# Kernel optimization log

Hardware: AMD Instinct MI355X
Metric: run time of the kernel (lower is better)

The kernel has to match this reference:

```python
"""Hybrid decoder trunk: DEPTH layers of one parallel-branch mixer sub-layer plus a final RMSNorm.

Each layer: xn = RMSNorm(x); one combined input projection xn @ w_in is partitioned among
  A) native sparse attention (8 heads, 2 kv groups): compressed-block, gathered top-k selected-block
     and sliding-window (512) branches, each with its own K/V, merged by per-head sigmoid gates,
  B) sliding-window GQA (window 128, 4 q heads / 2 kv heads) with learned per-head attention sinks,
  C) RWKV-7 time mixing (4 heads of 64) with data-dependent decay and vector-valued state update,
  plus one SiLU gate path per branch and 3*D_MODEL merge-gate logits.
Each branch output is multiplied by SiLU(its gate path), projected to D_MODEL, weighted by a
per-channel sigmoid gate, summed, passed through one output projection and added to x.
Input x: (BATCH, SEQ, D_MODEL) float32. Output: (BATCH, SEQ, D_MODEL).
"""
import jax, jax.numpy as jnp
from jax import lax

D_MODEL = 1024
BATCH = 8
SEQ = 2048
DEPTH = 2

HEAD_DIM = 64
NSA_HEADS = 8
NSA_KV_GROUPS = 2
NSA_WIDTH = NSA_HEADS * HEAD_DIM
CMP_STRIDE = 16
CMP_BLOCK = 2 * CMP_STRIDE
CMP_HIDDEN = 128
SLC_BLOCK = 64
SLC_TOPN = 16
NSA_WINDOW = 512
SLC_QUERY_BLOCK = 64
SWA_HEADS = 4
SWA_KV_HEADS = 2
SWA_WIDTH = SWA_HEADS * HEAD_DIM
SWA_WINDOW = 128
RWKV_HEADS = 4
RWKV_WIDTH = RWKV_HEADS * HEAD_DIM
DECAY_LORA = 64
ICLR_LORA = 64
VRES_LORA = 32
RWKV_SHIFT_WIDTH = 3 * RWKV_WIDTH + DECAY_LORA + ICLR_LORA

N_BRANCHES = 3
QUERY_BLOCK = 128
NORM_EPS = 1e-6
GN_EPS = 64e-5
NEG_INF = -1e30
FORCE = 1e9
F32 = jnp.float32

IN_SEGMENTS = (
    ("a_q", NSA_WIDTH),
    ("a_kv_cmp", 2 * NSA_KV_GROUPS * HEAD_DIM),
    ("a_kv_slc", 2 * NSA_KV_GROUPS * HEAD_DIM),
    ("a_kv_win", 2 * NSA_KV_GROUPS * HEAD_DIM),
    ("a_gate", 3 * NSA_HEADS),
    ("a_z", NSA_WIDTH),
    ("b_q", SWA_WIDTH),
    ("b_kv", 2 * SWA_KV_HEADS * HEAD_DIM),
    ("b_z", SWA_WIDTH),
    ("c_shift", RWKV_SHIFT_WIDTH),
    ("c_z", RWKV_WIDTH),
    ("merge", N_BRANCHES * D_MODEL),
)
N_IN = sum(size for _, size in IN_SEGMENTS)


def rms_norm(x, g):
    xf = x.astype(F32)
    y = xf * lax.rsqrt(jnp.mean(xf * xf, axis=-1, keepdims=True) + NORM_EPS)
    return (y * g.astype(F32)).astype(x.dtype)


def split_columns(h):
    out = {}
    off = 0
    for name, size in IN_SEGMENTS:
        out[name] = h[..., off:off + size]
        off += size
    return out


def masked_softmax(s, valid, sink=None):
    """float32 softmax over the last axis restricted to `valid`; optional sink logit joins the
    denominator only. Rows with no valid entry return zeros."""
    s = jnp.where(valid, s, NEG_INF)
    m = jnp.max(s, axis=-1, keepdims=True)
    if sink is not None:
        m = jnp.maximum(m, sink)
    p = jnp.where(valid, jnp.exp(s - m), 0.0)
    denom = jnp.sum(p, axis=-1, keepdims=True)
    if sink is not None:
        denom = denom + jnp.exp(sink - m)
    denom = jnp.where(denom > 0, denom, 1.0)
    return p / denom


def banded_attention(q, k, v, window, sink=None):
    """Causal sliding-window attention in 128-query banded blocks.
    q: (B,T,G,Hg,dh); k,v: (B,T,G,dh); sink: (G,Hg) or None. Query t sees keys t-window < s <= t."""
    b, t, g, hg, dh = q.shape
    nb = t // QUERY_BLOCK
    span = window + QUERY_BLOCK
    pad = ((0, 0), (window, 0), (0, 0), (0, 0))
    kp = jnp.pad(k, pad)
    vp = jnp.pad(v, pad)
    scale = dh ** -0.5
    sink_b = None if sink is None else sink.astype(F32)[None, :, :, None, None]

    def block(i):
        start = i * QUERY_BLOCK
        qb = lax.dynamic_slice_in_dim(q, start, QUERY_BLOCK, axis=1)
        kb = lax.dynamic_slice_in_dim(kp, start, span, axis=1)
        vb = lax.dynamic_slice_in_dim(vp, start, span, axis=1)
        s = jnp.einsum('bqghd,bkgd->bghqk', qb, kb, preferred_element_type=F32) * scale
        tpos = start + jnp.arange(QUERY_BLOCK)
        kpos = start - window + jnp.arange(span)
        rel = tpos[:, None] - kpos[None, :]
        valid = (rel >= 0) & (rel < window) & (kpos[None, :] >= 0)
        p = masked_softmax(s, valid, sink_b)
        return jnp.einsum('bghqk,bkgd->bqghd', p, vb.astype(F32)).astype(q.dtype)

    out = lax.map(block, jnp.arange(nb))
    return jnp.moveaxis(out, 0, 1).reshape(b, t, g, hg, dh)


def nsa_attention(q, kv_cmp, kv_slc, kv_win, gate_logits, pe_k, w1_k, w2_k, pe_v, w1_v, w2_v):
    """Native sparse attention. q: (B,T,NSA_WIDTH); kv_*: (B,T,2*G*dh); gate_logits: (B,T,3*H)."""
    b, t, _ = q.shape
    g, hg, dh = NSA_KV_GROUPS, NSA_HEADS // NSA_KV_GROUPS, HEAD_DIM
    q = q.reshape(b, t, g, hg, dh)
    scale = dh ** -0.5

    def kv_split(kv):
        kv = kv.reshape(b, t, 2, g, dh)
        return kv[:, :, 0], kv[:, :, 1]

    k_c, v_c = kv_split(kv_cmp)
    k_s, v_s = kv_split(kv_slc)
    k_w, v_w = kv_split(kv_win)

    n_cmp = t // CMP_STRIDE - 1

    def compress(z, pe, w1, w2):
        c = z.reshape(b, t // CMP_STRIDE, CMP_STRIDE, g, dh)
        blocks = jnp.concatenate([c[:, :-1], c[:, 1:]], axis=2) + pe[None, None, :, None, :]
        flat = jnp.moveaxis(blocks, 3, 2).reshape(b, n_cmp, g, CMP_BLOCK * dh)
        return jax.nn.silu(flat @ w1) @ w2

    kc = compress(k_c, pe_k, w1_k, w2_k)
    vc = compress(v_c, pe_v, w1_v, w2_v)
    s = jnp.einsum('btghd,bngd->bghtn', q, kc, preferred_element_type=F32) * scale
    tpos = jnp.arange(t)
    cmp_end = jnp.arange(n_cmp) * CMP_STRIDE + CMP_BLOCK - 1
    valid_c = cmp_end[None, :] <= tpos[:, None]
    p_cmp = masked_softmax(s, valid_c)
    o_cmp = jnp.einsum('bghtn,bngd->btghd', p_cmp, vc.astype(F32)).astype(q.dtype)

    n_slc = t // SLC_BLOCK
    n_sel = min(SLC_TOPN, n_slc)
    ci = jnp.arange(n_cmp)[:, None] * CMP_STRIDE
    sj = jnp.arange(n_slc)[None, :] * SLC_BLOCK
    overlap = ((ci < sj + SLC_BLOCK) & (ci + CMP_BLOCK > sj)).astype(F32)
    imp = jnp.einsum('bghtn,nj->bgtj', p_cmp, overlap)
    blk = jnp.arange(n_slc)[None, :]
    cur = (tpos // SLC_BLOCK)[:, None]
    forced = (blk == 0) | (blk == cur) | (blk == cur - 1)
    score = jnp.where(forced, FORCE, jnp.where(blk <= cur, imp, -FORCE))
    _, idx = lax.top_k(score, n_sel)

    ks = jnp.moveaxis(k_s.reshape(b, n_slc, SLC_BLOCK, g, dh), 3, 1)
    vs = jnp.moveaxis(v_s.reshape(b, n_slc, SLC_BLOCK, g, dh), 3, 1)
    nqb = t // SLC_QUERY_BLOCK
    q_blocks = jnp.moveaxis(q.reshape(b, nqb, SLC_QUERY_BLOCK, g, hg, dh), 1, 0)
    idx_blocks = jnp.moveaxis(idx.reshape(b, g, nqb, SLC_QUERY_BLOCK, n_sel), 2, 0)
    starts = jnp.arange(nqb) * SLC_QUERY_BLOCK
    bi = jnp.arange(b)[:, None, None, None]
    gi = jnp.arange(g)[None, :, None, None]

    def sel_block(args):
        qb, ib, start = args
        kg = ks[bi, gi, ib]
        vg = vs[bi, gi, ib]
        sc = jnp.einsum('bqghd,bgqnkd->bghqnk', qb, kg, preferred_element_type=F32) * scale
        kpos = ib[..., None] * SLC_BLOCK + jnp.arange(SLC_BLOCK)
        qpos = start + jnp.arange(SLC_QUERY_BLOCK)
        valid = (kpos <= qpos[None, None, :, None, None])[:, :, None]
        sc = sc.reshape(b, g, hg, SLC_QUERY_BLOCK, n_sel * SLC_BLOCK)
        valid = valid.reshape(b, g, 1, SLC_QUERY_BLOCK, n_sel * SLC_BLOCK)
        p = masked_softmax(sc, valid).reshape(b, g, hg, SLC_QUERY_BLOCK, n_sel, SLC_BLOCK)
        return jnp.einsum('bghqnk,bgqnkd->bqghd', p, vg.astype(F32)).astype(qb.dtype)

    o_slc = lax.map(sel_block, (q_blocks, idx_blocks, starts))
    o_slc = jnp.moveaxis(o_slc, 0, 1).reshape(b, t, g, hg, dh)

    o_win = banded_attention(q, k_w, v_w, NSA_WINDOW)

    gates = jax.nn.sigmoid(gate_logits.reshape(b, t, 3, g, hg))[..., None]
    o = gates[:, :, 0] * o_cmp + gates[:, :, 1] * o_slc + gates[:, :, 2] * o_win
    return o.reshape(b, t, NSA_WIDTH)


def swa_sink_attention(q, kv, sinks):
    b, t, _ = q.shape
    g, hg = SWA_KV_HEADS, SWA_HEADS // SWA_KV_HEADS
    q = q.reshape(b, t, g, hg, HEAD_DIM)
    kv = kv.reshape(b, t, 2, g, HEAD_DIM)
    o = banded_attention(q, kv[:, :, 0], kv[:, :, 1], SWA_WINDOW, sinks.reshape(g, hg))
    return o.reshape(b, t, SWA_WIDTH)


def token_shift(z, mu):
    prev = jnp.pad(z, ((0, 0), (1, 0), (0, 0)))[:, :-1]
    return z + (prev - z) * mu


def rwkv7_step(state, inp):
    r, w, k, v, a, bb = inp
    sa = jnp.einsum('bhvk,bhk->bhv', state, a)
    state = state * w[:, :, None, :] + sa[..., None] * bb[:, :, None, :] + v[..., None] * k[:, :, None, :]
    return state, jnp.einsum('bhvk,bhk->bhv', state, r)


def rwkv7_time_mix(feat, v_first, mu, w0, w2, a0, a2, k_k, k_a, r_k, ln_w, ln_b, v_res):
    """feat: (B,T,RWKV_SHIFT_WIDTH) projected r|k|v|decay-lora|iclr-lora features."""
    b, t, _ = feat.shape
    h, n, c = RWKV_HEADS, HEAD_DIM, RWKV_WIDTH
    xs = token_shift(feat, mu)
    r = xs[..., :c]
    k = xs[..., c:2 * c]
    v = xs[..., 2 * c:3 * c]
    wd = xs[..., 3 * c:3 * c + DECAY_LORA]
    ad = xs[..., 3 * c + DECAY_LORA:]
    w = -jax.nn.softplus(-(w0 + jnp.tanh(wd) @ w2)) - 0.5
    decay = jnp.exp(-jnp.exp(w.astype(F32)))
    if v_res is None:
        v_first = v
    else:
        v0, v1, v2 = v_res
        v = v + (v_first - v) * jax.nn.sigmoid(v0 + (v @ v1) @ v2)
    a = jax.nn.sigmoid(a0 + ad @ a2)
    kk = (k * k_k).reshape(b, t, h, n).astype(F32)
    kk = kk / jnp.maximum(jnp.sqrt(jnp.sum(kk * kk, axis=-1, keepdims=True)), 1e-12)
    k = k * (1.0 + (a - 1.0) * k_a)

    def heads(z):
        return z.reshape(b, t, h, n).astype(F32)

    r_h, k_h, v_h, a_h, w_h = heads(r), heads(k), heads(v), heads(a), heads(decay)
    seq_in = tuple(jnp.moveaxis(z, 1, 0) for z in (r_h, w_h, k_h, v_h, -kk, kk * a_h))
    state0 = jnp.zeros((b, h, n, n), F32)
    _, ys = lax.scan(rwkv7_step, state0, seq_in)
    y = jnp.moveaxis(ys, 0, 1)
    mean = jnp.mean(y, axis=-1, keepdims=True)
    var = jnp.mean(jnp.square(y - mean), axis=-1, keepdims=True)
    y = (y - mean) * lax.rsqrt(var + GN_EPS) * ln_w.astype(F32).reshape(h, n) + ln_b.astype(F32).reshape(h, n)
    y = y + jnp.sum(r_h * k_h * r_k.astype(F32), axis=-1, keepdims=True) * v_h
    return y.reshape(b, t, c).astype(feat.dtype), v_first


def setup_inputs(seed: int = 0) -> dict:
    key = jax.random.key(seed)
    keys = iter(jax.random.split(key, 40))
    L = DEPTH
    C = RWKV_WIDTH

    def nrm(shape, scale):
        return jax.random.normal(next(keys), shape, F32) * scale

    return {
        "x": nrm((BATCH, SEQ, D_MODEL), 1.0),
        "norm_g": 1.0 + nrm((L, D_MODEL), 0.02),
        "w_in": nrm((L, D_MODEL, N_IN), D_MODEL ** -0.5),
        "b_merge": nrm((L, N_BRANCHES, D_MODEL), 0.02),
        "cmp_pe_k": nrm((L, CMP_BLOCK, HEAD_DIM), 0.1),
        "cmp_w1_k": nrm((L, CMP_BLOCK * HEAD_DIM, CMP_HIDDEN), (CMP_BLOCK * HEAD_DIM) ** -0.5),
        "cmp_w2_k": nrm((L, CMP_HIDDEN, HEAD_DIM), CMP_HIDDEN ** -0.5),
        "cmp_pe_v": nrm((L, CMP_BLOCK, HEAD_DIM), 0.1),
        "cmp_w1_v": nrm((L, CMP_BLOCK * HEAD_DIM, CMP_HIDDEN), (CMP_BLOCK * HEAD_DIM) ** -0.5),
        "cmp_w2_v": nrm((L, CMP_HIDDEN, HEAD_DIM), CMP_HIDDEN ** -0.5),
        "swa_sinks": nrm((L, SWA_HEADS), 0.5),
        "rwkv_mu": jax.random.uniform(next(keys), (L, RWKV_SHIFT_WIDTH), F32),
        "rwkv_w0": jax.random.uniform(next(keys), (L, C), F32, -6.0, -1.0),
        "rwkv_w2": nrm((L, DECAY_LORA, C), 0.5 * DECAY_LORA ** -0.5),
        "rwkv_a0": nrm((L, C), 0.5),
        "rwkv_a2": nrm((L, ICLR_LORA, C), 0.5 * ICLR_LORA ** -0.5),
        "rwkv_k_k": 0.85 + nrm((L, C), 0.02),
        "rwkv_k_a": 1.0 + nrm((L, C), 0.02),
        "rwkv_r_k": nrm((L, RWKV_HEADS, HEAD_DIM), 0.1),
        "rwkv_ln_w": 1.0 + nrm((L, C), 0.02),
        "rwkv_ln_b": nrm((L, C), 0.02),
        "rwkv_v0": nrm((L - 1, C), 0.5),
        "rwkv_v1": nrm((L - 1, C, VRES_LORA), C ** -0.5),
        "rwkv_v2": nrm((L - 1, VRES_LORA, C), 0.5 * VRES_LORA ** -0.5),
        "proj_a": nrm((L, NSA_WIDTH, D_MODEL), NSA_WIDTH ** -0.5),
        "proj_b": nrm((L, SWA_WIDTH, D_MODEL), SWA_WIDTH ** -0.5),
        "proj_c": nrm((L, RWKV_WIDTH, D_MODEL), RWKV_WIDTH ** -0.5),
        "w_out": nrm((L, D_MODEL, D_MODEL), D_MODEL ** -0.5),
        "final_g": 1.0 + nrm((D_MODEL,), 0.02),
    }


def reference(x, norm_g, w_in, b_merge, cmp_pe_k, cmp_w1_k, cmp_w2_k, cmp_pe_v, cmp_w1_v, cmp_w2_v,
              swa_sinks, rwkv_mu, rwkv_w0, rwkv_w2, rwkv_a0, rwkv_a2, rwkv_k_k, rwkv_k_a, rwkv_r_k,
              rwkv_ln_w, rwkv_ln_b, rwkv_v0, rwkv_v1, rwkv_v2, proj_a, proj_b, proj_c, w_out, final_g):
    b, t, d = x.shape
    v_first = None
    for l in range(DEPTH):
        xn = rms_norm(x, norm_g[l])
        cols = split_columns(xn @ w_in[l])
        y_a = nsa_attention(cols["a_q"], cols["a_kv_cmp"], cols["a_kv_slc"], cols["a_kv_win"], cols["a_gate"],
                            cmp_pe_k[l], cmp_w1_k[l], cmp_w2_k[l], cmp_pe_v[l], cmp_w1_v[l], cmp_w2_v[l])
        y_a = y_a * jax.nn.silu(cols["a_z"])
        y_b = swa_sink_attention(cols["b_q"], cols["b_kv"], swa_sinks[l]) * jax.nn.silu(cols["b_z"])
        v_res = None if l == 0 else (rwkv_v0[l - 1], rwkv_v1[l - 1], rwkv_v2[l - 1])
        y_c, v_first = rwkv7_time_mix(cols["c_shift"], v_first, rwkv_mu[l], rwkv_w0[l], rwkv_w2[l],
                                      rwkv_a0[l], rwkv_a2[l], rwkv_k_k[l], rwkv_k_a[l], rwkv_r_k[l],
                                      rwkv_ln_w[l], rwkv_ln_b[l], v_res)
        y_c = y_c * jax.nn.silu(cols["c_z"])
        gates = jax.nn.sigmoid(cols["merge"].reshape(b, t, N_BRANCHES, d) + b_merge[l])
        mixed = (gates[:, :, 0] * (y_a @ proj_a[l])
                 + gates[:, :, 1] * (y_b @ proj_b[l])
                 + gates[:, :, 2] * (y_c @ proj_c[l]))
        x = x + mixed @ w_out[l]
    return rms_norm(x, final_g)
```

## Files before the change

kernel.hip:

```cpp
#include <hip/hip_runtime.h>
#include <hip/hip_cooperative_groups.h>
#include <cstdio>
namespace cg = cooperative_groups;

#define DI __device__ __forceinline__
typedef unsigned short bf16_t;
typedef short bf16x8 __attribute__((ext_vector_type(8)));
typedef short s16x4 __attribute__((ext_vector_type(4)));
typedef float f32x16 __attribute__((ext_vector_type(16)));
typedef __bf16 bfv2 __attribute__((ext_vector_type(2)));
typedef float fv2 __attribute__((ext_vector_type(2)));
#define MFMA32(a, b, c) __builtin_amdgcn_mfma_f32_32x32x16_bf16((a), (b), (c), 0, 0, 0)

DI unsigned pack2(float a, float b) { fv2 v = {a, b}; return __builtin_bit_cast(unsigned, __builtin_convertvector(v, bfv2)); }
DI bf16_t f2bf(float a) { return (bf16_t)(pack2(a, 0.f) & 0xffffu); }
DI float bflo(unsigned u) { return __uint_as_float(u << 16); }
DI float bfhi(unsigned u) { return __uint_as_float(u & 0xffff0000u); }
DI float bf2f(bf16_t u) { return __uint_as_float(((unsigned)u) << 16); }
DI float sigmoidf_(float x) { return 1.f / (1.f + __expf(-x)); }
DI float siluf_(float x) { return x / (1.f + __expf(-x)); }
DI int tidx() { int t = threadIdx.x; asm volatile("" : "+v"(t)); return t; }
DI int bidx() { int b = blockIdx.x; asm volatile("" : "+s"(b)); return b; }
DI int crow(int i, int h) { return (i & 3) + 8 * (i >> 2) + 4 * h; }

constexpr int T_ = 2048, NTOK = 16384, HS = 3840, NIN = 6808;
constexpr int C_AQ = 0, C_KC = 512, C_VC = 640, C_KS = 768, C_KW = 1024, C_AZ = 1280, C_BQ = 1792, C_BK = 2048,
              C_BZ = 2304, C_R = 2560, C_K = 2816, C_V = 3072, C_WD = 3328, C_CZ = 3456, C_GATE = 3712;

constexpr size_t al256(size_t x) { return (x + 255) & ~(size_t)255; }
constexpr size_t O_WTA = 0;
constexpr size_t O_WTM = O_WTA + (size_t)3840 * 1024 * 2;
constexpr size_t O_WTP = O_WTM + (size_t)3072 * 1024 * 2;
constexpr size_t O_WTO = O_WTP + (size_t)1024 * 1024 * 2;
constexpr size_t O_W1K = O_WTO + (size_t)1024 * 1024 * 2;
constexpr size_t O_W1V = O_W1K + (size_t)128 * 2048 * 2;
constexpr size_t O_W2K = O_W1V + (size_t)128 * 2048 * 2;
constexpr size_t O_W2V = O_W2K + (size_t)64 * 128 * 2;
constexpr size_t O_PEB = O_W2V + (size_t)64 * 128 * 2;
constexpr size_t O_LW2 = O_PEB + 1024;
constexpr size_t O_LA2 = O_LW2 + 256 * 64 * 2;
constexpr size_t O_V1T = O_LA2 + 256 * 64 * 2;
constexpr size_t O_V2T = O_V1T + 32 * 256 * 2;
constexpr size_t O_CNT = O_V2T + 256 * 32 * 2;
constexpr size_t O_BAR = O_CNT + 256;
constexpr size_t O_XN = O_BAR + 16384;
constexpr size_t O_H = O_XN + (size_t)NTOK * 1024 * 2;
constexpr size_t O_VT = O_H + (size_t)NTOK * HS * 2;
constexpr size_t O_KC = O_VT + (size_t)3 * 8 * 2 * 64 * 2048 * 2;
constexpr size_t O_VCT = O_KC + (size_t)16 * 128 * 64 * 2;
constexpr size_t O_VF = O_VCT + (size_t)16 * 128 * 64 * 2;
constexpr size_t O_YR = O_VF + (size_t)NTOK * 256 * 2;
constexpr size_t O_BON = O_YR + (size_t)NTOK * 256 * 2;
constexpr size_t O_PR = O_BON + (size_t)NTOK * 4 * 4;
constexpr size_t WS_TOTAL = O_PR + (size_t)NTOK * 4 * 384 * 2;

#ifndef PROBE
#define PROBE 0
#endif
struct Params {
  const float* in[29];
  float* out;
  char* ws;
};

constexpr int SMEM_BYTES = 73728;
constexpr int LDT = 72;

DI void gemm_core(f32x16 (&acc)[2][2], const bf16_t* a0, const bf16_t* a1, const bf16_t* a2, const bf16_t* a3, long aks,
                  const bf16_t* b0, const bf16_t* b1, const bf16_t* b2, const bf16_t* b3, int KT, bf16_t* sm) {
  const int tid = tidx(), lane = tid & 63, w = tid >> 6, wm = w >> 1, wn = w & 1, h = lane >> 5, r31 = lane & 31;
  bf16_t* As = sm;
  bf16_t* Bs = sm + 2 * 128 * LDT;
  const int wr = (tid >> 3), wc = (tid & 7) * 8;
#pragma unroll
  for (int i = 0; i < 2; ++i)
#pragma unroll
    for (int j = 0; j < 2; ++j)
#pragma unroll
      for (int e = 0; e < 16; ++e) acc[i][j][e] = 0.f;
  uint4 ra0, ra1, ra2, ra3, rb0, rb1, rb2, rb3;
  ra0 = *(const uint4*)a0; ra1 = *(const uint4*)a1; ra2 = *(const uint4*)a2; ra3 = *(const uint4*)a3;
  rb0 = *(const uint4*)b0; rb1 = *(const uint4*)b1; rb2 = *(const uint4*)b2; rb3 = *(const uint4*)b3;
  __syncthreads();
  {
    bf16_t* A_ = As; bf16_t* B_ = Bs;
    *(uint4*)(A_ + (wr)*LDT + wc) = ra0; *(uint4*)(A_ + (wr + 32) * LDT + wc) = ra1;
    *(uint4*)(A_ + (wr + 64) * LDT + wc) = ra2; *(uint4*)(A_ + (wr + 96) * LDT + wc) = ra3;
    *(uint4*)(B_ + (wr)*LDT + wc) = rb0; *(uint4*)(B_ + (wr + 32) * LDT + wc) = rb1;
    *(uint4*)(B_ + (wr + 64) * LDT + wc) = rb2; *(uint4*)(B_ + (wr + 96) * LDT + wc) = rb3;
  }
  __syncthreads();
  for (int kt = 0; kt < KT; ++kt) {
    const int cur = kt & 1;
    if (kt + 1 < KT) {
      const long ao = (long)(kt + 1) * aks; const int bo = (kt + 1) * 64;
      ra0 = *(const uint4*)(a0 + ao); ra1 = *(const uint4*)(a1 + ao); ra2 = *(const uint4*)(a2 + ao); ra3 = *(const uint4*)(a3 + ao);
      rb0 = *(const uint4*)(b0 + bo); rb1 = *(const uint4*)(b1 + bo); rb2 = *(const uint4*)(b2 + bo); rb3 = *(const uint4*)(b3 + bo);
    }
    __builtin_amdgcn_sched_barrier(0);
    const bf16_t* A_ = As + cur * 128 * LDT + (wm * 64 + r31) * LDT + 8 * h;
    const bf16_t* B_ = Bs + cur * 128 * LDT + (wn * 64 + r31) * LDT + 8 * h;
#pragma unroll
    for (int s = 0; s < 4; ++s) {
      bf16x8 fa0 = *(const bf16x8*)(A_ + 16 * s);
      bf16x8 fa1 = *(const bf16x8*)(A_ + 32 * LDT + 16 * s);
      bf16x8 fb0 = *(const bf16x8*)(B_ + 16 * s);
      bf16x8 fb1 = *(const bf16x8*)(B_ + 32 * LDT + 16 * s);
      acc[0][0] = MFMA32(fa0, fb0, acc[0][0]);
      acc[0][1] = MFMA32(fa0, fb1, acc[0][1]);
      acc[1][0] = MFMA32(fa1, fb0, acc[1][0]);
      acc[1][1] = MFMA32(fa1, fb1, acc[1][1]);
    }
    __builtin_amdgcn_sched_barrier(0);
    if (kt + 1 < KT) {
      bf16_t* A2 = As + (cur ^ 1) * 128 * LDT; bf16_t* B2 = Bs + (cur ^ 1) * 128 * LDT;
      *(uint4*)(A2 + (wr)*LDT + wc) = ra0; *(uint4*)(A2 + (wr + 32) * LDT + wc) = ra1;
      *(uint4*)(A2 + (wr + 64) * LDT + wc) = ra2; *(uint4*)(A2 + (wr + 96) * LDT + wc) = ra3;
      *(uint4*)(B2 + (wr)*LDT + wc) = rb0; *(uint4*)(B2 + (wr + 32) * LDT + wc) = rb1;
      *(uint4*)(B2 + (wr + 64) * LDT + wc) = rb2; *(uint4*)(B2 + (wr + 96) * LDT + wc) = rb3;
    }
    __syncthreads();
  }
}

DI void gemm_plain(f32x16 (&acc)[2][2], const bf16_t* A, long lda, int m0, const bf16_t* Bt, long ldb, int n0, int K, bf16_t* sm) {
  const int tid = tidx(), wr = tid >> 3, wc = (tid & 7) * 8;
  const bf16_t* a0 = A + (long)(m0 + wr) * lda + wc;
  const bf16_t* b0 = Bt + (long)(n0 + wr) * ldb + wc;
  gemm_core(acc, a0, a0 + 32 * lda, a0 + 64 * lda, a0 + 96 * lda, 64, b0, b0 + 32 * ldb, b0 + 64 * ldb, b0 + 96 * ldb, K >> 6, sm);
}

struct TJob { const float* src; int ld; int mode; bf16_t* dst; int ldd; int ntn; int ntk; };

DI TJob get_job(int j, const Params& p, int l) {
  char* ws = p.ws;
  TJob t;
  switch (j) {
    case 0: t = {p.in[2] + (size_t)l * 1024 * NIN, NIN, 1, (bf16_t*)(ws + O_WTA), 1024, 60, 16}; break;
    case 1: t = {p.in[2] + (size_t)l * 1024 * NIN + 3736, NIN, 0, (bf16_t*)(ws + O_WTM), 1024, 48, 16}; break;
    case 2: t = {p.in[24] + (size_t)l * 512 * 1024, 1024, 0, (bf16_t*)(ws + O_WTP), 1024, 16, 8}; break;
    case 3: t = {p.in[25] + (size_t)l * 256 * 1024, 1024, 0, (bf16_t*)(ws + O_WTP) + 512, 1024, 16, 4}; break;
    case 4: t = {p.in[26] + (size_t)l * 256 * 1024, 1024, 0, (bf16_t*)(ws + O_WTP) + 768, 1024, 16, 4}; break;
    case 5: t = {p.in[27] + (size_t)l * 1024 * 1024, 1024, 0, (bf16_t*)(ws + O_WTO), 1024, 16, 16}; break;
    case 6: t = {p.in[5] + (size_t)l * 2048 * 128, 128, 0, (bf16_t*)(ws + O_W1K), 2048, 2, 32}; break;
    case 7: t = {p.in[8] + (size_t)l * 2048 * 128, 128, 0, (bf16_t*)(ws + O_W1V), 2048, 2, 32}; break;
    case 8: t = {p.in[6] + (size_t)l * 128 * 64, 64, 0, (bf16_t*)(ws + O_W2K), 128, 1, 2}; break;
    case 9: t = {p.in[9] + (size_t)l * 128 * 64, 64, 0, (bf16_t*)(ws + O_W2V), 128, 1, 2}; break;
    case 10: t = {p.in[13] + (size_t)l * 64 * 256, 256, 0, (bf16_t*)(ws + O_LW2), 64, 4, 1}; break;
    default: t = {p.in[15] + (size_t)l * 64 * 256, 256, 0, (bf16_t*)(ws + O_LA2), 64, 4, 1}; break;
  }
  return t;
}

DI void transpose_tile(const TJob& jb, int n0, int k0, float* tile) {
  const int tid = tidx();
  const int n4 = (tid & 15) * 4;
  const int c = n0 + n4;
  int oc = c; bool valid = true;
  if (jb.mode == 1) {
    if (c < 1280) oc = c; else if (c < 3712) oc = c + 24; else if (c < 3736) oc = c - 3712 + 1280; else { oc = 0; valid = false; }
  }
#pragma unroll
  for (int pz = 0; pz < 4; ++pz) {
    const int kk = (tid >> 4) + 16 * pz;
    float4 v = make_float4(0.f, 0.f, 0.f, 0.f);
    if (valid) v = *(const float4*)(jb.src + (size_t)(k0 + kk) * jb.ld + oc);
    tile[kk * 65 + n4 + 0] = v.x; tile[kk * 65 + n4 + 1] = v.y; tile[kk * 65 + n4 + 2] = v.z; tile[kk * 65 + n4 + 3] = v.w;
  }
  __syncthreads();
#pragma unroll
  for (int pz = 0; pz < 2; ++pz) {
    const int q = tid + 256 * pz;
    const int nn = q >> 3, kc = (q & 7) * 8;
    uint4 o;
    o.x = pack2(tile[(kc + 0) * 65 + nn], tile[(kc + 1) * 65 + nn]);
    o.y = pack2(tile[(kc + 2) * 65 + nn], tile[(kc + 3) * 65 + nn]);
    o.z = pack2(tile[(kc + 4) * 65 + nn], tile[(kc + 5) * 65 + nn]);
    o.w = pack2(tile[(kc + 6) * 65 + nn], tile[(kc + 7) * 65 + nn]);
    *(uint4*)(jb.dst + (size_t)(n0 + nn) * jb.ldd + k0 + kc) = o;
  }
  __syncthreads();
}

DI float wave_sum(float v) {
#pragma unroll
  for (int o = 32; o > 0; o >>= 1) v += __shfl_xor(v, o, 64);
  return v;
}

DI void rmsnorm_rows(const float* x, const float* g, bf16_t* outb, float* outf) {
  const int lane = tidx() & 63, w = tidx() >> 6;
  for (int it = bidx(); it < NTOK / 4; it += gridDim.x) {
    const int row = it * 4 + w;
    const float* xr = x + (size_t)row * 1024;
    float4 v[4]; float ss = 0.f;
#pragma unroll
    for (int i = 0; i < 4; ++i) { v[i] = *(const float4*)(xr + lane * 4 + 256 * i); ss += v[i].x * v[i].x + v[i].y * v[i].y + v[i].z * v[i].z + v[i].w * v[i].w; }
    ss = wave_sum(ss);
    const float rs = rsqrtf(ss * (1.f / 1024.f) + 1e-6f);
#pragma unroll
    for (int i = 0; i < 4; ++i) {
      const float4 gg = *(const float4*)(g + lane * 4 + 256 * i);
      const float o0 = v[i].x * rs * gg.x, o1 = v[i].y * rs * gg.y, o2 = v[i].z * rs * gg.z, o3 = v[i].w * rs * gg.w;
      if (outf) { *(float4*)(outf + (size_t)row * 1024 + lane * 4 + 256 * i) = make_float4(o0, o1, o2, o3); }
      else { uint2 o; o.x = pack2(o0, o1); o.y = pack2(o2, o3); *(uint2*)(outb + (size_t)row * 1024 + lane * 4 + 256 * i) = o; }
    }
  }
}

DI void phase0(const Params& p, int l, char* smraw) {
  float* tile = (float*)smraw;
  for (int id = bidx(); id < 2380; id += gridDim.x) {
    int rem = id;
    for (int j = 0; j < 12; ++j) {
      TJob jb = get_job(j, p, l);
      const int cnt = jb.ntn * jb.ntk;
      if (rem < cnt) { transpose_tile(jb, (rem / jb.ntk) * 64, (rem % jb.ntk) * 64, tile); break; }
      rem -= cnt;
    }
  }
  const float* xin = (l == 0) ? p.in[0] : p.out;
  rmsnorm_rows(xin, p.in[1] + l * 1024, (bf16_t*)(p.ws + O_XN), nullptr);
  const int gtid = bidx() * 256 + tidx(), nth = gridDim.x * 256;
  if (l == 1) {
    bf16_t* v1t = (bf16_t*)(p.ws + O_V1T); bf16_t* v2t = (bf16_t*)(p.ws + O_V2T);
    const float* v1 = p.in[22]; const float* v2 = p.in[23];
    for (int idx = gtid; idx < 8192; idx += nth) {
      { const int j = idx >> 8, c = idx & 255; v1t[idx] = f2bf(v1[c * 32 + j]); }
      { const int c = idx >> 5, j = idx & 31; v2t[idx] = f2bf(v2[j * 256 + c]); }
    }
  }
  {
    bf16_t* kc = (bf16_t*)(p.ws + O_KC); bf16_t* vct = (bf16_t*)(p.ws + O_VCT);
    for (int idx = gtid; idx < 1024; idx += nth) {
      const int bg = idx >> 6, d = idx & 63;
      kc[(bg * 128 + 127) * 64 + d] = 0; vct[(bg * 64 + d) * 128 + 127] = 0;
    }
    if (gtid == 0) { ((int*)(p.ws + O_CNT))[l] = 0; }
  }
  {
    const int lane = tidx() & 63, gw = bidx() * 4 + (tidx() >> 6), nw = gridDim.x * 4;
    float* peb = (float*)(p.ws + O_PEB);
    for (int o = gw; o < 256; o += nw) {
      const int which = o >> 7, n = o & 127;
      const float* pe = (which ? p.in[7] : p.in[4]) + (size_t)l * 2048;
      const float* w1 = (which ? p.in[8] : p.in[5]) + (size_t)l * 2048 * 128;
      float s = 0.f;
      for (int k = lane; k < 2048; k += 64) s += pe[k] * w1[(size_t)k * 128 + n];
      s = wave_sum(s);
      if (lane == 0) peb[o] = s;
    }
  }
}

DI void phase1(const Params& p, char* smraw) {
  bf16_t* sm = (bf16_t*)smraw;
  const bf16_t* xn = (const bf16_t*)(p.ws + O_XN);
  const bf16_t* wta = (const bf16_t*)(p.ws + O_WTA);
  bf16_t* hb = (bf16_t*)(p.ws + O_H);
  bf16_t* vt = (bf16_t*)(p.ws + O_VT);
  const int lane = tidx() & 63, w = tidx() >> 6, wm = w >> 1, wn = w & 1, h = lane >> 5, r31 = lane & 31;
  for (int tile = bidx(); tile < 128 * 30; tile += gridDim.x) {
    const int mt = tile / 30, nt = tile % 30;
    f32x16 acc[2][2];
    gemm_plain(acc, xn, 1024, mt * 128, wta, 1024, nt * 128, 1024, sm);
    const int which = (nt == 7) ? 0 : (nt == 9) ? 1 : (nt == 17) ? 2 : -1;
    if (which < 0) {
#pragma unroll
      for (int i = 0; i < 2; ++i)
#pragma unroll
        for (int j = 0; j < 2; ++j) {
          const int n = nt * 128 + wn * 64 + 32 * j + r31;
#pragma unroll
          for (int e = 0; e < 16; ++e) {
            const int m = mt * 128 + wm * 64 + 32 * i + crow(e, h);
            hb[(size_t)m * HS + n] = f2bf(acc[i][j][e]);
          }
        }
    } else {
#pragma unroll
      for (int i = 0; i < 2; ++i)
#pragma unroll
        for (int j = 0; j < 2; ++j) {
          const int nl = wn * 64 + 32 * j + r31;
#pragma unroll
          for (int q = 0; q < 4; ++q) {
            const int m = mt * 128 + wm * 64 + 32 * i + 8 * q + 4 * h;
            const int b = m >> 11, t = m & 2047;
            uint2 o; o.x = pack2(acc[i][j][4 * q], acc[i][j][4 * q + 1]); o.y = pack2(acc[i][j][4 * q + 2], acc[i][j][4 * q + 3]);
            *(uint2*)(vt + ((size_t)((which * 8 + b) * 128 + nl)) * 2048 + t) = o;
          }
        }
    }
  }
}

DI void compress_tile(const Params& p, int which, int mt, char* smraw) {
  bf16_t* sm = (bf16_t*)smraw;
  const bf16_t* hb = (const bf16_t*)(p.ws + O_H);
  const bf16_t* w1t = (const bf16_t*)(p.ws + (which ? O_W1V : O_W1K));
  const bf16_t* w2t = (const bf16_t*)(p.ws + (which ? O_W2V : O_W2K));
  const float* peb = (const float*)(p.ws + O_PEB) + which * 128;
  const int tid = tidx(), lane = tid & 63, w = tid >> 6, wm = w >> 1, wn = w & 1, h = lane >> 5, r31 = lane & 31;
  const int wr = tid >> 3, wc = (tid & 7) * 8;
  const int col0 = which ? C_VC : C_KC;
  const bf16_t* ap[4];
#pragma unroll
  for (int i = 0; i < 4; ++i) {
    int m = mt * 128 + wr + 32 * i; if (m >= 2032) m = 0;
    const int b = m / 254, rem = m - b * 254, n = rem >> 1, g = rem & 1;
    ap[i] = hb + ((size_t)(b * 2048 + 16 * n)) * HS + col0 + g * 64 + wc;
  }
  const bf16_t* b0 = w1t + (size_t)wr * 2048 + wc;
  f32x16 acc[2][2];
  gemm_core(acc, ap[0], ap[1], ap[2], ap[3], HS, b0, b0 + 32 * 2048, b0 + 64 * 2048, b0 + 96 * 2048, 32, sm);
  bf16_t* Hs = sm;
#pragma unroll
  for (int i = 0; i < 2; ++i)
#pragma unroll
    for (int j = 0; j < 2; ++j) {
      const int n = wn * 64 + 32 * j + r31;
      const float bias = peb[n];
#pragma unroll
      for (int e = 0; e < 16; ++e) {
        const int r = wm * 64 + 32 * i + crow(e, h);
        Hs[r * 136 + n] = f2bf(siluf_(acc[i][j][e] + bias));
      }
    }
  __syncthreads();
  f32x16 o2[2];
#pragma unroll
  for (int j = 0; j < 2; ++j)
#pragma unroll
    for (int e = 0; e < 16; ++e) o2[j][e] = 0.f;
#pragma unroll
  for (int s = 0; s < 8; ++s) {
    const bf16x8 fa = *(const bf16x8*)(Hs + (w * 32 + r31) * 136 + 16 * s + 8 * h);
#pragma unroll
    for (int j = 0; j < 2; ++j) {
      const bf16x8 fb = *(const bf16x8*)(w2t + (32 * j + r31) * 128 + 16 * s + 8 * h);
      o2[j] = MFMA32(fa, fb, o2[j]);
    }
  }
  bf16_t* kc = (bf16_t*)(p.ws + O_KC); bf16_t* vct = (bf16_t*)(p.ws + O_VCT);
#pragma unroll
  for (int j = 0; j < 2; ++j) {
    const int d = 32 * j + r31;
#pragma unroll
    for (int e = 0; e < 16; ++e) {
      const int m = mt * 128 + w * 32 + crow(e, h);
      if (m < 2032) {
        const int b = m / 254, rem = m - b * 254, n = rem >> 1, g = rem & 1;
        if (which == 0) kc[((size_t)((b * 2 + g) * 128 + n)) * 64 + d] = f2bf(o2[j][e]);
        else vct[((size_t)((b * 2 + g) * 64 + d)) * 128 + n] = f2bf(o2[j][e]);
      }
    }
  }
  __syncthreads();
}

DI void rwkv_prep(const Params& p, int l, int item, char* smraw) {
  const bf16_t* hb = (const bf16_t*)(p.ws + O_H);
  bf16_t* A1 = (bf16_t*)smraw;
  bf16_t* A2 = A1 + 64 * LDT;
  bf16_t* A3 = A2 + 64 * LDT;
  const int tid = tidx(), lane = tid & 63, w = tid >> 6, h = lane >> 5, r31 = lane & 31;
  const int T0 = item * 64;
  const float* mu = p.in[11] + l * 896;
  __syncthreads();
  for (int idx = tid; idx < 64 * 16; idx += 256) {
    const int tok = idx >> 4, c8 = idx & 15;
    const size_t m = (size_t)(T0 + tok);
    const uint4 z = *(const uint4*)(hb + m * HS + C_WD + c8 * 8);
    uint4 zp = make_uint4(0, 0, 0, 0);
    if (((T0 + tok) & 2047) != 0) zp = *(const uint4*)(hb + (m - 1) * HS + C_WD + c8 * 8);
    const unsigned zz[4] = {z.x, z.y, z.z, z.w}, pp[4] = {zp.x, zp.y, zp.z, zp.w};
    unsigned oo[4];
#pragma unroll
    for (int e = 0; e < 4; ++e) {
      const float m0 = mu[768 + c8 * 8 + 2 * e], m1 = mu[768 + c8 * 8 + 2 * e + 1];
      float x0 = bflo(zz[e]), x1 = bfhi(zz[e]);
      x0 = x0 + (bflo(pp[e]) - x0) * m0; x1 = x1 + (bfhi(pp[e]) - x1) * m1;
      if (c8 < 8) { x0 = tanhf(x0); x1 = tanhf(x1); }
      oo[e] = pack2(x0, x1);
    }
    bf16_t* dst = (c8 < 8) ? (A1 + tok * LDT + c8 * 8) : (A2 + tok * LDT + (c8 - 8) * 8);
    *(uint4*)dst = make_uint4(oo[0], oo[1], oo[2], oo[3]);
  }
  if (l == 1) {
    for (int idx = tid; idx < 64 * 32; idx += 256) {
      const int tok = idx >> 5, c8 = idx & 31;
      const size_t m = (size_t)(T0 + tok);
      const uint4 z = *(const uint4*)(hb + m * HS + C_V + c8 * 8);
      uint4 zp = make_uint4(0, 0, 0, 0);
      if (((T0 + tok) & 2047) != 0) zp = *(const uint4*)(hb + (m - 1) * HS + C_V + c8 * 8);
      const unsigned zz[4] = {z.x, z.y, z.z, z.w}, pp[4] = {zp.x, zp.y, zp.z, zp.w};
      unsigned oo[4];
#pragma unroll
      for (int e = 0; e < 4; ++e) {
        const float m0 = mu[512 + c8 * 8 + 2 * e], m1 = mu[512 + c8 * 8 + 2 * e + 1];
        float x0 = bflo(zz[e]), x1 = bfhi(zz[e]);
        x0 = x0 + (bflo(pp[e]) - x0) * m0; x1 = x1 + (bfhi(pp[e]) - x1) * m1;
        oo[e] = pack2(x0, x1);
      }
      *(uint4*)(A3 + tok * 264 + c8 * 8) = make_uint4(oo[0], oo[1], oo[2], oo[3]);
    }
  }
  __syncthreads();
  const bf16_t* lw2 = (const bf16_t*)(p.ws + O_LW2);
  const bf16_t* la2 = (const bf16_t*)(p.ws + O_LA2);
  const bf16_t* v1t = (const bf16_t*)(p.ws + O_V1T);
  const bf16_t* v2t = (const bf16_t*)(p.ws + O_V2T);
  const float* w0 = p.in[12] + l * 256; const float* a0 = p.in[14] + l * 256;
  const float* kkw = p.in[16] + l * 256; const float* kaw = p.in[17] + l * 256; const float* rkw = p.in[18] + l * 256;
  const float* v0 = p.in[21];
  bf16_t* vf = (bf16_t*)(p.ws + O_VF);
  bf16_t* pr = (bf16_t*)(p.ws + O_PR);
  float* bon = (float*)(p.ws + O_BON);
#pragma unroll 1
  for (int tt = 0; tt < 2; ++tt) {
    const int tokl = 32 * tt + r31;
    const size_t m = (size_t)(T0 + tokl);
    const bool first = (((T0 + tokl) & 2047) == 0);
    const int b = (int)(m >> 11), t = (int)(m & 2047);
    float ss = 0.f;
#pragma unroll
    for (int nt = 0; nt < 2; ++nt)
#pragma unroll
      for (int q = 0; q < 4; ++q) {
        const int c = w * 64 + 32 * nt + 8 * q + 4 * h;
        const uint2 zk = *(const uint2*)(hb + m * HS + C_K + c);
        uint2 pk_ = make_uint2(0, 0);
        if (!first) pk_ = *(const uint2*)(hb + (m - 1) * HS + C_K + c);
        const float4 muk = *(const float4*)(mu + 256 + c);
        const float4 kw4 = *(const float4*)(kkw + c);
        float x0 = bflo(zk.x), x1 = bfhi(zk.x), x2 = bflo(zk.y), x3 = bfhi(zk.y);
        x0 = (x0 + (bflo(pk_.x) - x0) * muk.x) * kw4.x; x1 = (x1 + (bfhi(pk_.x) - x1) * muk.y) * kw4.y;
        x2 = (x2 + (bflo(pk_.y) - x2) * muk.z) * kw4.z; x3 = (x3 + (bfhi(pk_.y) - x3) * muk.w) * kw4.w;
        ss += x0 * x0 + x1 * x1 + x2 * x2 + x3 * x3;
      }
    ss += __shfl_xor(ss, 32, 64);
    const float inv = 1.f / fmaxf(sqrtf(ss), 1e-12f);
    float bsum = 0.f;
    bf16_t* prow = pr + ((size_t)((b * 4 + w) * 2048 + t)) * 384;
#pragma unroll 1
    for (int nt = 0; nt < 2; ++nt) {
      f32x16 aw, aa, av;
#pragma unroll
      for (int e = 0; e < 16; ++e) { aw[e] = 0.f; aa[e] = 0.f; av[e] = 0.f; }
#pragma unroll
      for (int s = 0; s < 4; ++s) {
        const bf16x8 f1 = *(const bf16x8*)(A1 + (32 * tt + r31) * LDT + 16 * s + 8 * h);
        const bf16x8 f2 = *(const bf16x8*)(A2 + (32 * tt + r31) * LDT + 16 * s + 8 * h);
        const bf16x8 gw = *(const bf16x8*)(lw2 + (w * 64 + 32 * nt + r31) * 64 + 16 * s + 8 * h);
        const bf16x8 ga = *(const bf16x8*)(la2 + (w * 64 + 32 * nt + r31) * 64 + 16 * s + 8 * h);
        aw = MFMA32(gw, f1, aw);
        aa = MFMA32(ga, f2, aa);
      }
      if (l == 1) {
        f32x16 t1;
#pragma unroll
        for (int e = 0; e < 16; ++e) t1[e] = 0.f;
#pragma unroll
        for (int s = 0; s < 16; ++s) {
          const bf16x8 fv = *(const bf16x8*)(A3 + (32 * tt + r31) * 264 + 16 * s + 8 * h);
          const bf16x8 g1 = *(const bf16x8*)(v1t + r31 * 256 + 16 * s + 8 * h);
          t1 = MFMA32(g1, fv, t1);
        }
#pragma unroll
        for (int s = 0; s < 2; ++s) {
          unsigned pk[4];
#pragma unroll
          for (int e = 0; e < 4; ++e) pk[e] = pack2(t1[8 * s + 2 * e], t1[8 * s + 2 * e + 1]);
          const bf16x8 fb = __builtin_bit_cast(bf16x8, make_uint4(pk[0], pk[1], pk[2], pk[3]));
          const bf16_t* vr = v2t + (w * 64 + 32 * nt + r31) * 32 + 16 * s + 4 * h;
          const uint2 lo = *(const uint2*)vr; const uint2 hi = *(const uint2*)(vr + 8);
          const bf16x8 fa = __builtin_bit_cast(bf16x8, make_uint4(lo.x, lo.y, hi.x, hi.y));
          av = MFMA32(fa, fb, av);
        }
      }
#pragma unroll
      for (int q = 0; q < 4; ++q) {
        const int cl = 32 * nt + 8 * q + 4 * h;
        const int c = w * 64 + cl;
        const uint2 zr = *(const uint2*)(hb + m * HS + C_R + c);
        const uint2 zk = *(const uint2*)(hb + m * HS + C_K + c);
        const uint2 zv = *(const uint2*)(hb + m * HS + C_V + c);
        uint2 pr_ = make_uint2(0, 0), pk_ = make_uint2(0, 0), pv_ = make_uint2(0, 0);
        if (!first) {
          pr_ = *(const uint2*)(hb + (m - 1) * HS + C_R + c);
          pk_ = *(const uint2*)(hb + (m - 1) * HS + C_K + c);
          pv_ = *(const uint2*)(hb + (m - 1) * HS + C_V + c);
        }
        uint2 vfl = make_uint2(0, 0);
        if (l == 1) vfl = *(const uint2*)(vf + m * 256 + c);
        float orr[4], ou[4], okp[4], ovv[4], oa[4], ob[4];
#pragma unroll
        for (int e = 0; e < 4; ++e) {
          const int cc = c + e; const int i = 4 * q + e;
          const unsigned zru = (e < 2) ? zr.x : zr.y, zku = (e < 2) ? zk.x : zk.y, zvu = (e < 2) ? zv.x : zv.y;
          const unsigned pru = (e < 2) ? pr_.x : pr_.y, pku = (e < 2) ? pk_.x : pk_.y, pvu = (e < 2) ? pv_.x : pv_.y;
          const unsigned vfu = (e < 2) ? vfl.x : vfl.y;
          float xr = (e & 1) ? bfhi(zru) : bflo(zru), xk = (e & 1) ? bfhi(zku) : bflo(zku), xv = (e & 1) ? bfhi(zvu) : bflo(zvu);
          const float qr = (e & 1) ? bfhi(pru) : bflo(pru), qk = (e & 1) ? bfhi(pku) : bflo(pku), qv = (e & 1) ? bfhi(pvu) : bflo(pvu);
          xr = xr + (qr - xr) * mu[cc]; xk = xk + (qk - xk) * mu[256 + cc]; xv = xv + (qv - xv) * mu[512 + cc];
          const float wl = w0[cc] + aw[i];
          const float sp = -wl;
          const float spv = (sp > 20.f) ? sp : log1pf(__expf(sp));
          const float wlog = -spv - 0.5f;
          const float ew = __expf(wlog);
          const float u = -expm1f(-ew);
          const float a = sigmoidf_(a0[cc] + aa[i]);
          if (l == 1) {
            const float vfirst = (e & 1) ? bfhi(vfu) : bflo(vfu);
            xv = xv + (vfirst - xv) * sigmoidf_(v0[cc] + av[i]);
          }
          const float kk = xk * kkw[cc] * inv;
          const float kp = xk * (1.f + (a - 1.f) * kaw[cc]);
          bsum += xr * kp * rkw[cc];
          orr[e] = xr; ou[e] = u; okp[e] = kp; ovv[e] = xv; oa[e] = -kk; ob[e] = kk * a;
        }
        uint2 o;
        o.x = pack2(orr[0], orr[1]); o.y = pack2(orr[2], orr[3]); *(uint2*)(prow + 0 * 64 + cl) = o;
        o.x = pack2(ou[0], ou[1]); o.y = pack2(ou[2], ou[3]); *(uint2*)(prow + 1 * 64 + cl) = o;
        o.x = pack2(okp[0], okp[1]); o.y = pack2(okp[2], okp[3]); *(uint2*)(prow + 2 * 64 + cl) = o;
        o.x = pack2(ovv[0], ovv[1]); o.y = pack2(ovv[2], ovv[3]); *(uint2*)(prow + 3 * 64 + cl) = o;
        if (l == 0) *(uint2*)(vf + m * 256 + c) = o;
        o.x = pack2(oa[0], oa[1]); o.y = pack2(oa[2], oa[3]); *(uint2*)(prow + 4 * 64 + cl) = o;
        o.x = pack2(ob[0], ob[1]); o.y = pack2(ob[2], ob[3]); *(uint2*)(prow + 5 * 64 + cl) = o;
      }
    }
    bsum += __shfl_xor(bsum, 32, 64);
    if (h == 0) bon[m * 4 + w] = bsum;
  }
  __syncthreads();
}

DI float dpp_add(float x, const int ctrl_sel) {
  int xi = __float_as_int(x), yi;
  if (ctrl_sel == 0) yi = __builtin_amdgcn_update_dpp(0, xi, 0xB1, 0xF, 0xF, true);
  else if (ctrl_sel == 1) yi = __builtin_amdgcn_update_dpp(0, xi, 0x4E, 0xF, 0xF, true);
  else if (ctrl_sel == 2) yi = __builtin_amdgcn_update_dpp(0, xi, 0x141, 0xF, 0xF, true);
  else yi = __builtin_amdgcn_update_dpp(0, xi, 0x140, 0xF, 0xF, true);
  return x + __int_as_float(yi);
}
DI float row16_sum(float x) { x = dpp_add(x, 0); x = dpp_add(x, 1); x = dpp_add(x, 2); x = dpp_add(x, 3); return x; }

DI void rwkv_scan(const Params& p, int item, char* smraw) {
  const int rg = item & 3, hd = (item >> 2) & 3, b = item >> 4;
  float* stage = (float*)smraw;
  const bf16_t* pr = (const bf16_t*)(p.ws + O_PR) + ((size_t)((b * 4 + hd) * 2048)) * 384;
  bf16_t* yr = (bf16_t*)(p.ws + O_YR);
  const int tid = tidx(), row = tid >> 4, kq = tid & 15;
  fv2 S01 = {0.f, 0.f}, S23 = {0.f, 0.f};
  uint4 g0, g1, g2;
  g0 = *(const uint4*)(pr + (size_t)(tid)*8); g1 = *(const uint4*)(pr + (size_t)(tid + 256) * 8); g2 = *(const uint4*)(pr + (size_t)(tid + 512) * 8);
  __syncthreads();
  __builtin_amdgcn_s_setprio(3);
  auto put = [&](const uint4& g, int idx, float* dstbase) {
    const int e0 = idx * 8; const int arr = (e0 % 384) >> 6;
    float f[8] = {bflo(g.x), bfhi(g.x), bflo(g.y), bfhi(g.y), bflo(g.z), bfhi(g.z), bflo(g.w), bfhi(g.w)};
    if (arr == 1) {
#pragma unroll
      for (int e = 0; e < 8; ++e) f[e] = 1.f - f[e];
    }
    *(float4*)(dstbase + e0) = make_float4(f[0], f[1], f[2], f[3]);
    *(float4*)(dstbase + e0 + 4) = make_float4(f[4], f[5], f[6], f[7]);
  };
  put(g0, tid, stage); put(g1, tid + 256, stage); put(g2, tid + 512, stage);
  __syncthreads();
  for (int ch = 0; ch < 128; ++ch) {
    const int cur = ch & 1;
    if (ch + 1 < 128) {
      const bf16_t* src = pr + (size_t)(ch + 1) * 16 * 384;
      g0 = *(const uint4*)(src + (size_t)(tid)*8); g1 = *(const uint4*)(src + (size_t)(tid + 256) * 8); g2 = *(const uint4*)(src + (size_t)(tid + 512) * 8);
    }
    const float* st = stage + cur * 16 * 384 + 4 * kq;
    const float* sv = stage + cur * 16 * 384 + 3 * 64 + 16 * rg + row;
    float ykeep = 0.f;
    float4 r4 = *(const float4*)(st + 0 * 64), w4 = *(const float4*)(st + 1 * 64), k4 = *(const float4*)(st + 2 * 64);
    float4 a4 = *(const float4*)(st + 4 * 64), b4 = *(const float4*)(st + 5 * 64);
    float v = sv[0];
#pragma unroll
    for (int s = 0; s < 16; ++s) {
      const float4 cr = r4, cw = w4, ck = k4, ca = a4, cb = b4; const float cv = v;
      if (s < 15) {
        const float* sp = st + (s + 1) * 384;
        r4 = *(const float4*)(sp + 0 * 64); w4 = *(const float4*)(sp + 1 * 64); k4 = *(const float4*)(sp + 2 * 64);
        a4 = *(const float4*)(sp + 4 * 64); b4 = *(const float4*)(sp + 5 * 64);
        v = sv[(s + 1) * 384];
      }
      const fv2 a01 = {ca.x, ca.y}, a23 = {ca.z, ca.w}, w01 = {cw.x, cw.y}, w23 = {cw.z, cw.w};
      const fv2 k01 = {ck.x, ck.y}, k23 = {ck.z, ck.w}, b01 = {cb.x, cb.y}, b23 = {cb.z, cb.w};
      const fv2 r01 = {cr.x, cr.y}, r23 = {cr.z, cr.w};
      const fv2 vv = {cv, cv};
      fv2 pa = S01 * a01; pa = __builtin_elementwise_fma(S23, a23, pa);
      float sa = pa.x + pa.y;
      const fv2 t01 = __builtin_elementwise_fma(S01, w01, vv * k01);
      const fv2 t23 = __builtin_elementwise_fma(S23, w23, vv * k23);
      sa = row16_sum(sa);
      const fv2 sav = {sa, sa};
      S01 = __builtin_elementwise_fma(sav, b01, t01);
      S23 = __builtin_elementwise_fma(sav, b23, t23);
      fv2 py = S01 * r01; py = __builtin_elementwise_fma(S23, r23, py);
      float y = py.x + py.y;
      y = row16_sum(y);
      ykeep = (kq == s) ? y : ykeep;
    }
    if (ch + 1 < 128) {
      float* dst = stage + (cur ^ 1) * 16 * 384;
      put(g0, tid, dst); put(g1, tid + 256, dst); put(g2, tid + 512, dst);
    }
    yr[((size_t)(b * 2048 + ch * 16 + kq)) * 256 + hd * 64 + 16 * rg + row] = f2bf(ykeep);
    __syncthreads();
  }
  __builtin_amdgcn_s_setprio(0);
  __syncthreads();
}

constexpr float SL2 = 0.125f * 1.4426950408889634f;

template <int MODE>
DI void attn_loop(const bf16_t* kb, long kstride, const bf16_t* vtb, long vstride, int jlo, int jhi,
                  const bf16x8 (&qf)[4], int qpos, unsigned sel, unsigned uni, int W,
                  f32x16 (&o)[2], float& m, float& l, bf16_t* Ks, bf16_t* Vs) {
  const int tid = tidx(), lane = tid & 63, h = lane >> 5, r31 = lane & 31;
  const int lr = tid >> 3, lc = (tid & 7) * 8;
  int j = jlo;
  if (MODE == 1) { while (j <= jhi && !((uni >> j) & 1)) ++j; }
  uint4 k0, k1, v0, v1;
  if (j <= jhi) {
    k0 = *(const uint4*)(kb + (long)(64 * j + lr) * kstride + lc); k1 = *(const uint4*)(kb + (long)(64 * j + lr + 32) * kstride + lc);
    v0 = *(const uint4*)(vtb + (long)lr * vstride + 64 * j + lc); v1 = *(const uint4*)(vtb + (long)(lr + 32) * vstride + 64 * j + lc);
  }
  while (j <= jhi) {
    __syncthreads();
    *(uint4*)(Ks + lr * LDT + lc) = k0; *(uint4*)(Ks + (lr + 32) * LDT + lc) = k1;
    *(uint4*)(Vs + lr * LDT + lc) = v0; *(uint4*)(Vs + (lr + 32) * LDT + lc) = v1;
    __syncthreads();
    int jn = j + 1;
    if (MODE == 1) { while (jn <= jhi && !((uni >> jn) & 1)) ++jn; }
    if (jn <= jhi) {
      k0 = *(const uint4*)(kb + (long)(64 * jn + lr) * kstride + lc); k1 = *(const uint4*)(kb + (long)(64 * jn + lr + 32) * kstride + lc);
      v0 = *(const uint4*)(vtb + (long)lr * vstride + 64 * jn + lc); v1 = *(const uint4*)(vtb + (long)(lr + 32) * vstride + 64 * jn + lc);
    }
    __builtin_amdgcn_sched_barrier(0);
    f32x16 s[2];
#pragma unroll
    for (int kt = 0; kt < 2; ++kt) {
#pragma unroll
      for (int e = 0; e < 16; ++e) s[kt][e] = 0.f;
#pragma unroll
      for (int si = 0; si < 4; ++si) {
        const bf16x8 fa = *(const bf16x8*)(Ks + (32 * kt + r31) * LDT + 16 * si + 8 * h);
        s[kt] = MFMA32(fa, qf[si], s[kt]);
      }
    }
    const bool selj = (MODE == 1) ? (((sel >> j) & 1) != 0) : true;
    float mx = -1e30f;
#pragma unroll
    for (int kt = 0; kt < 2; ++kt)
#pragma unroll
      for (int e = 0; e < 16; ++e) {
        const int key = 64 * j + 32 * kt + crow(e, h);
        bool valid;
        if (MODE == 0) valid = (16 * key + 31 <= qpos);
        else if (MODE == 1) valid = selj && (key <= qpos);
        else valid = (key <= qpos) && (qpos - key < W);
        const float v = valid ? s[kt][e] * SL2 : -1e30f;
        s[kt][e] = v; mx = fmaxf(mx, v);
      }
    mx = fmaxf(mx, __shfl_xor(mx, 32, 64));
    const float mnew = fmaxf(m, mx);
    const float alpha = __builtin_amdgcn_exp2f(m - mnew);
    m = mnew; l *= alpha;
#pragma unroll
    for (int e = 0; e < 16; ++e) { o[0][e] *= alpha; o[1][e] *= alpha; }
#pragma unroll
    for (int kt = 0; kt < 2; ++kt)
#pragma unroll
      for (int e = 0; e < 16; ++e) {
        const float pv = (s[kt][e] > -1e29f) ? __builtin_amdgcn_exp2f(s[kt][e] - mnew) : 0.f;
        l += pv; s[kt][e] = pv;
      }
#pragma unroll
    for (int kt = 0; kt < 2; ++kt)
#pragma unroll
      for (int sp = 0; sp < 2; ++sp) {
        const bf16x8 fb = __builtin_bit_cast(bf16x8, make_uint4(pack2(s[kt][8 * sp + 0], s[kt][8 * sp + 1]), pack2(s[kt][8 * sp + 2], s[kt][8 * sp + 3]),
                                                               pack2(s[kt][8 * sp + 4], s[kt][8 * sp + 5]), pack2(s[kt][8 * sp + 6], s[kt][8 * sp + 7])));
#pragma unroll
        for (int dt = 0; dt < 2; ++dt) {
          const bf16_t* vr = Vs + (32 * dt + r31) * LDT + 32 * kt + 16 * sp + 4 * h;
          const uint2 lo = *(const uint2*)vr; const uint2 hi = *(const uint2*)(vr + 8);
          const bf16x8 fa = __builtin_bit_cast(bf16x8, make_uint4(lo.x, lo.y, hi.x, hi.y));
          o[dt] = MFMA32(fa, fb, o[dt]);
        }
      }
    j = jn;
  }
}

DI void zero_o(f32x16 (&o)[2]) {
#pragma unroll
  for (int e = 0; e < 16; ++e) { o[0][e] = 0.f; o[1][e] = 0.f; }
}

DI void nsa_item(const Params& p, int item, char* smraw, bool wr = true) {
  const int qb = 63 - (item >> 4), bg = item & 15, b = bg >> 1, g = bg & 1;
  bf16_t* Ks = (bf16_t*)smraw; bf16_t* Vs = Ks + 64 * LDT;
  float* imp = (float*)(smraw + 18432);
  float* scs = (float*)(smraw + 18432 + 16896);
  unsigned* selm = (unsigned*)(smraw + 18432 + 16896 + 4224);
  const bf16_t* hb = (const bf16_t*)(p.ws + O_H);
  bf16_t* hw = (bf16_t*)(p.ws + O_H);
  const bf16_t* vt = (const bf16_t*)(p.ws + O_VT);
  const int tid = tidx(), lane = tid & 63, w = tid >> 6, h = lane >> 5, r31 = lane & 31;
  const int H = g * 4 + w;
  const int qpos = 32 * qb + r31;
  const size_t mrow = (size_t)b * 2048 + qpos;
  const int cur = qb >> 1;
  bf16x8 qf[4];
#pragma unroll
  for (int s = 0; s < 4; ++s) qf[s] = *(const bf16x8*)(hb + mrow * HS + C_AQ + H * 64 + 16 * s + 8 * h);
  const float g0 = sigmoidf_(bf2f(hb[mrow * HS + C_GATE + 0 * 8 + H]));
  const float g1 = sigmoidf_(bf2f(hb[mrow * HS + C_GATE + 1 * 8 + H]));
  const float g2 = sigmoidf_(bf2f(hb[mrow * HS + C_GATE + 2 * 8 + H]));
  f32x16 ot[2], o[2];
  float m, l;
  const bf16_t* kcb = (const bf16_t*)(p.ws + O_KC) + (size_t)bg * 128 * 64;
  const bf16_t* vcb = (const bf16_t*)(p.ws + O_VCT) + (size_t)bg * 64 * 128;
  const int ntile = (2 * qb + 1 + 63) >> 6;
  zero_o(o); m = -1e30f; l = 0.f;
  attn_loop<0>(kcb, 64, vcb, 128, 0, ntile - 1, qf, qpos, 0u, 0u, 0, o, m, l, Ks, Vs);
  float lt = l + __shfl_xor(l, 32, 64);
  float inv = (lt > 0.f) ? 1.f / lt : 0.f;
#pragma unroll
  for (int e = 0; e < 16; ++e) { ot[0][e] = g0 * inv * o[0][e]; ot[1][e] = g0 * inv * o[1][e]; }
  unsigned sel, uni;
  if (cur < 16) {
    sel = (1u << (cur + 1)) - 1u; uni = sel;
  } else {
    float p3[16];
    const int lr = tid >> 3, lc = (tid & 7) * 8;
    float* impw = imp + w * 32 * 33 + r31 * 33;
#pragma unroll
    for (int jt = 0; jt < 2; ++jt) {
      __syncthreads();
      *(uint4*)(Ks + lr * LDT + lc) = *(const uint4*)(kcb + (size_t)(64 * jt + lr) * 64 + lc);
      *(uint4*)(Ks + (lr + 32) * LDT + lc) = *(const uint4*)(kcb + (size_t)(64 * jt + lr + 32) * 64 + lc);
      __syncthreads();
#pragma unroll
      for (int kt = 0; kt < 2; ++kt) {
        f32x16 s;
#pragma unroll
        for (int e = 0; e < 16; ++e) s[e] = 0.f;
#pragma unroll
        for (int si = 0; si < 4; ++si) {
          const bf16x8 fa = *(const bf16x8*)(Ks + (32 * kt + r31) * LDT + 16 * si + 8 * h);
          s = MFMA32(fa, qf[si], s);
        }
#pragma unroll
        for (int q = 0; q < 4; ++q) {
          float sum4 = 0.f, last = 0.f;
#pragma unroll
          for (int e = 0; e < 4; ++e) {
            const int key = 64 * jt + 32 * kt + 8 * q + 4 * h + e;
            const bool valid = (16 * key + 31 <= qpos);
            const float pv = valid ? __builtin_amdgcn_exp2f(s[4 * q + e] * SL2 - m) * inv : 0.f;
            sum4 += pv; last = pv;
          }
          impw[16 * jt + 8 * kt + 2 * q + h] = sum4;
          p3[jt * 8 + kt * 4 + q] = last;
        }
      }
    }
    __syncthreads();
#pragma unroll
    for (int jt = 0; jt < 2; ++jt)
#pragma unroll
      for (int kt = 0; kt < 2; ++kt)
#pragma unroll
        for (int q = 0; q < 4; ++q) {
          const int j1 = 16 * jt + 8 * kt + 2 * q + h + 1;
          if (j1 < 32) impw[j1] += p3[jt * 8 + kt * 4 + q];
        }
    __syncthreads();
    {
      const int ql = tid >> 3, jj = tid & 7;
#pragma unroll
      for (int e = 0; e < 4; ++e) {
        const int j = jj * 4 + e;
        float sc;
        if (j == 0 || j == cur || j == cur - 1) sc = 1e9f;
        else if (j <= cur) sc = ((imp[(0 * 32 + ql) * 33 + j] + imp[(1 * 32 + ql) * 33 + j]) + imp[(2 * 32 + ql) * 33 + j]) + imp[(3 * 32 + ql) * 33 + j];
        else sc = -1e9f;
        scs[ql * 33 + j] = sc;
      }
      if (tid < 33) selm[tid] = 0u;
    }
    __syncthreads();
    {
      const int ql = tid >> 3, jj = tid & 7;
      unsigned bits = 0u;
#pragma unroll
      for (int e = 0; e < 4; ++e) {
        const int j = jj * 4 + e;
        const float my = scs[ql * 33 + j];
        int rank = 0;
        for (int j2 = 0; j2 < 32; ++j2) {
          const float o2 = scs[ql * 33 + j2];
          rank += (o2 > my || (o2 == my && j2 < j)) ? 1 : 0;
        }
        if (rank < 16) bits |= (1u << j);
      }
      atomicOr(&selm[ql], bits);
      atomicOr(&selm[32], bits);
    }
    __syncthreads();
    sel = selm[r31]; uni = selm[32];
  }
  zero_o(o); m = -1e30f; l = 0.f;
  attn_loop<1>(hb + (size_t)b * 2048 * HS + C_KS + g * 64, HS, vt + ((size_t)((0 * 8 + b) * 128 + g * 64)) * 2048, 2048, 0, cur, qf, qpos, sel, uni, 0, o, m, l, Ks, Vs);
  lt = l + __shfl_xor(l, 32, 64);
  inv = (lt > 0.f) ? 1.f / lt : 0.f;
#pragma unroll
  for (int e = 0; e < 16; ++e) { ot[0][e] += g1 * inv * o[0][e]; ot[1][e] += g1 * inv * o[1][e]; }
  zero_o(o); m = -1e30f; l = 0.f;
  const int lo_ = 32 * qb - 511;
  const int jlo = (lo_ <= 0) ? 0 : (lo_ >> 6);
  attn_loop<2>(hb + (size_t)b * 2048 * HS + C_KW + g * 64, HS, vt + ((size_t)((1 * 8 + b) * 128 + g * 64)) * 2048, 2048, jlo, cur, qf, qpos, 0u, 0u, 512, o, m, l, Ks, Vs);
  lt = l + __shfl_xor(l, 32, 64);
  inv = (lt > 0.f) ? 1.f / lt : 0.f;
#pragma unroll
  for (int e = 0; e < 16; ++e) { ot[0][e] += g2 * inv * o[0][e]; ot[1][e] += g2 * inv * o[1][e]; }
#pragma unroll
  for (int dt = 0; dt < 2; ++dt)
#pragma unroll
    for (int q = 0; q < 4; ++q) {
      const int d = 32 * dt + 8 * q + 4 * h;
      bf16_t* zp = hw + mrow * HS + C_AZ + H * 64 + d;
      const uint2 z = *(const uint2*)zp;
      uint2 ov;
      ov.x = pack2(ot[dt][4 * q] * siluf_(bflo(z.x)), ot[dt][4 * q + 1] * siluf_(bfhi(z.x)));
      ov.y = pack2(ot[dt][4 * q + 2] * siluf_(bflo(z.y)), ot[dt][4 * q + 3] * siluf_(bfhi(z.y)));
      if (wr) *(uint2*)zp = ov;
    }
  __syncthreads();
}

DI void swa_item(const Params& p, int l_, int item, char* smraw, bool wr = true) {
  const int qb = 31 - (item >> 4), bg = item & 15, b = bg >> 1, g = bg & 1;
  bf16_t* Ks = (bf16_t*)smraw; bf16_t* Vs = Ks + 64 * LDT;
  const bf16_t* hb = (const bf16_t*)(p.ws + O_H);
  bf16_t* hw = (bf16_t*)(p.ws + O_H);
  const bf16_t* vt = (const bf16_t*)(p.ws + O_VT);
  const int tid = tidx(), lane = tid & 63, w = tid >> 6, h = lane >> 5, r31 = lane & 31;
  const int H = g * 2 + (w & 1);
  const int qpos = 64 * qb + 32 * (w >> 1) + r31;
  const size_t mrow = (size_t)b * 2048 + qpos;
  bf16x8 qf[4];
#pragma unroll
  for (int s = 0; s < 4; ++s) qf[s] = *(const bf16x8*)(hb + mrow * HS + C_BQ + H * 64 + 16 * s + 8 * h);
  const float sink = p.in[10][l_ * 4 + H] * 1.4426950408889634f;
  f32x16 o[2];
  zero_o(o);
  float m = sink, l = (h == 0) ? 1.f : 0.f;
  const int jlo = (qb >= 2) ? qb - 2 : 0;
  attn_loop<2>(hb + (size_t)b * 2048 * HS + C_BK + g * 64, HS, vt + ((size_t)((2 * 8 + b) * 128 + g * 64)) * 2048, 2048, jlo, qb, qf, qpos, 0u, 0u, 128, o, m, l, Ks, Vs);
  const float lt = l + __shfl_xor(l, 32, 64);
  const float inv = (lt > 0.f) ? 1.f / lt : 0.f;
#pragma unroll
  for (int dt = 0; dt < 2; ++dt)
#pragma unroll
    for (int q = 0; q < 4; ++q) {
      const int d = 32 * dt + 8 * q + 4 * h;
      bf16_t* zp = hw + mrow * HS + C_BZ + H * 64 + d;
      const uint2 z = *(const uint2*)zp;
      uint2 ov;
      ov.x = pack2(inv * o[dt][4 * q] * siluf_(bflo(z.x)), inv * o[dt][4 * q + 1] * siluf_(bfhi(z.x)));
      ov.y = pack2(inv * o[dt][4 * q + 2] * siluf_(bflo(z.y)), inv * o[dt][4 * q + 3] * siluf_(bfhi(z.y)));
      if (wr) *(uint2*)zp = ov;
    }
  __syncthreads();
}

DI void rwkv_post(const Params& p, int l) {
  const int lane = tidx() & 63, w = tidx() >> 6;
  const bf16_t* yr = (const bf16_t*)(p.ws + O_YR);
  const bf16_t* pr = (const bf16_t*)(p.ws + O_PR);
  const float* bon = (const float*)(p.ws + O_BON);
  bf16_t* hw = (bf16_t*)(p.ws + O_H);
  const float* lnw = p.in[19] + l * 256; const float* lnb = p.in[20] + l * 256;
  for (int it = bidx(); it < NTOK; it += gridDim.x) {
    const size_t m = (size_t)it; const int hd = w;
    const int b = it >> 11, t = it & 2047;
    const float y = bf2f(yr[m * 256 + hd * 64 + lane]);
    const float mean = wave_sum(y) * (1.f / 64.f);
    const float dlt = y - mean;
    const float var = wave_sum(dlt * dlt) * (1.f / 64.f);
    const float v = bf2f(pr[((size_t)((b * 4 + hd) * 2048 + t)) * 384 + 3 * 64 + lane]);
    float o = dlt * rsqrtf(var + 64e-5f) * lnw[hd * 64 + lane] + lnb[hd * 64 + lane] + bon[m * 4 + hd] * v;
    bf16_t* zp = hw + m * HS + C_CZ + hd * 64 + lane;
    o *= siluf_(bf2f(*zp));
    *zp = f2bf(o);
  }
}

DI void phase5(const Params& p, int l, char* smraw) {
  bf16_t* sm = (bf16_t*)smraw;
  const bf16_t* xn = (const bf16_t*)(p.ws + O_XN);
  const bf16_t* hb = (const bf16_t*)(p.ws + O_H);
  const bf16_t* wtm = (const bf16_t*)(p.ws + O_WTM);
  const bf16_t* wtp = (const bf16_t*)(p.ws + O_WTP);
  bf16_t* mixed = (bf16_t*)(p.ws + O_PR);
  const float* bm = p.in[3] + l * 3072;
  const int lane = tidx() & 63, w = tidx() >> 6, wm = w >> 1, wn = w & 1, h = lane >> 5, r31 = lane & 31;
  for (int tile = bidx(); tile < 128 * 8; tile += gridDim.x) {
    const int mt = tile >> 3, nt = tile & 7;
    unsigned mxp[2][2][8];
#pragma unroll
    for (int i = 0; i < 2; ++i)
#pragma unroll
      for (int j = 0; j < 2; ++j)
#pragma unroll
        for (int e = 0; e < 8; ++e) mxp[i][j][e] = 0u;
#pragma unroll 1
    for (int br = 0; br < 3; ++br) {
      const int zc = (br == 0) ? C_AZ : (br == 1) ? C_BZ : C_CZ;
      const int kof = (br == 0) ? 0 : (br == 1) ? 512 : 768;
      const int kk = (br == 0) ? 512 : 256;
      f32x16 acc[2][2];
      gemm_plain(acc, xn, 1024, mt * 128, wtm + (size_t)br * 1024 * 1024, 1024, nt * 128, 1024, sm);
      unsigned gt[2][2][8];
#pragma unroll
      for (int i = 0; i < 2; ++i)
#pragma unroll
        for (int j = 0; j < 2; ++j) {
          const float bias = bm[br * 1024 + nt * 128 + wn * 64 + 32 * j + r31];
#pragma unroll
          for (int e = 0; e < 8; ++e) gt[i][j][e] = pack2(sigmoidf_(acc[i][j][2 * e] + bias), sigmoidf_(acc[i][j][2 * e + 1] + bias));
        }
      gemm_plain(acc, hb + zc, HS, mt * 128, wtp + kof, 1024, nt * 128, kk, sm);
#pragma unroll
      for (int i = 0; i < 2; ++i)
#pragma unroll
        for (int j = 0; j < 2; ++j)
#pragma unroll
          for (int e = 0; e < 8; ++e)
            mxp[i][j][e] = pack2(bflo(mxp[i][j][e]) + bflo(gt[i][j][e]) * acc[i][j][2 * e], bfhi(mxp[i][j][e]) + bfhi(gt[i][j][e]) * acc[i][j][2 * e + 1]);
    }
#pragma unroll
    for (int i = 0; i < 2; ++i)
#pragma unroll
      for (int j = 0; j < 2; ++j) {
        const int n = nt * 128 + wn * 64 + 32 * j + r31;
#pragma unroll
        for (int e = 0; e < 16; ++e) {
          const int m = mt * 128 + wm * 64 + 32 * i + crow(e, h);
          mixed[(size_t)m * 1024 + n] = (bf16_t)((e & 1) ? (mxp[i][j][e >> 1] >> 16) : (mxp[i][j][e >> 1] & 0xffffu));
        }
      }
  }
}

DI void phase6(const Params& p, int l, char* smraw) {
  bf16_t* sm = (bf16_t*)smraw;
  const bf16_t* mixed = (const bf16_t*)(p.ws + O_PR);
  const bf16_t* wto = (const bf16_t*)(p.ws + O_WTO);
  const float* xin = (l == 0) ? p.in[0] : p.out;
  const int lane = tidx() & 63, w = tidx() >> 6, wm = w >> 1, wn = w & 1, h = lane >> 5, r31 = lane & 31;
  for (int tile = bidx(); tile < 128 * 8; tile += gridDim.x) {
    const int mt = tile >> 3, nt = tile & 7;
    f32x16 acc[2][2];
    gemm_plain(acc, mixed, 1024, mt * 128, wto, 1024, nt * 128, 1024, sm);
#pragma unroll
    for (int i = 0; i < 2; ++i)
#pragma unroll
      for (int j = 0; j < 2; ++j) {
        const int n = nt * 128 + wn * 64 + 32 * j + r31;
#pragma unroll
        for (int e = 0; e < 16; ++e) {
          const int m = mt * 128 + wm * 64 + 32 * i + crow(e, h);
          const size_t idx = (size_t)m * 1024 + n;
          p.out[idx] = xin[idx] + acc[i][j][e];
        }
      }
  }
}

#define XB_TMO      128
#define XB_XCNT(j)  (256  + 64 * (j))
#define XB_XSUB(j)  (1280 + 64 * (j))
#define XB_XGEN(j)  (2304 + 64 * (j))
#define XB_TOP      3328
#define XB_TOPGEN   3392
#define XCD_BAR_WORDS 3456
#define XB_SPIN_CAP (1u << 18)
#define LAS __attribute__((address_space(3)))

__device__ __forceinline__ unsigned xb_ld(unsigned* p)              { return __hip_atomic_load(p, __ATOMIC_RELAXED, __HIP_MEMORY_SCOPE_AGENT); }
__device__ __forceinline__ unsigned xb_add(unsigned* p, unsigned v) { return __hip_atomic_fetch_add(p, v, __ATOMIC_RELAXED, __HIP_MEMORY_SCOPE_AGENT); }
__device__ __forceinline__ unsigned xb_xcc_id() { return (unsigned)__builtin_amdgcn_s_getreg((3 << 11) | 20) & 0xFu; }
#define XB_SPIN(cond, bar) do { unsigned _sp = 0; while (cond) { __builtin_amdgcn_s_sleep(1); \
    if ((++_sp & 255u) == 0u) { if (xb_ld(&(bar)[XB_TMO])) break; if (_sp > XB_SPIN_CAP) { atomicAdd(&(bar)[XB_TMO], 1u); break; } } } } while (0)

struct XcdBarrier {
    unsigned* bar; unsigned x;
    volatile LAS unsigned* st;
};

__device__ __forceinline__ XcdBarrier xcd_barrier_post(unsigned* bar, volatile LAS unsigned* st) {
    XcdBarrier b; b.bar = bar; b.x = xb_xcc_id(); b.st = st;
    if (threadIdx.x == 0) (void)xb_add(&bar[XB_XCNT(b.x)], 1u);
    return b;
}
__device__ __forceinline__ void xcd_barrier_complete(unsigned* bar, unsigned x, unsigned& nloc, unsigned& nx) {
    const unsigned G = gridDim.x * gridDim.y * gridDim.z;
    unsigned sum, cnt, mine, sp = 0u;
    for (;;) {
        sum = 0u; cnt = 0u; mine = 0u;
#pragma unroll
        for (unsigned j = 0; j < 16; ++j) { const unsigned c = xb_ld(&bar[XB_XCNT(j)]); sum += c; cnt += (c > 0u) ? 1u : 0u; mine = (j == x) ? c : mine; }
        if (sum == G) break;
        __builtin_amdgcn_s_sleep(1);
        if ((++sp & 255u) == 0u) { if (xb_ld(&bar[XB_TMO])) break; if (sp > XB_SPIN_CAP) { atomicAdd(&bar[XB_TMO], 1u); break; } }
    }
    nloc = mine > 0u ? mine : 1u; nx = cnt > 0u ? cnt : 1u;
}

__device__ __forceinline__ void xcd_barrier(const XcdBarrier& b) {
    asm volatile("s_waitcnt vmcnt(0)" ::: "memory");
    __syncthreads();
    if (threadIdx.x == 0) {
        unsigned* bar = b.bar;
        __builtin_amdgcn_s_waitcnt(0);
        unsigned nloc = b.st[0], nx = b.st[1];
        if (nloc == 0u) { xcd_barrier_complete(bar, b.x, nloc, nx); b.st[0] = nloc; b.st[1] = nx; }
        const unsigned old = xb_add(&bar[XB_XSUB(b.x)], 1u);
        const unsigned gen = old / nloc;
        if (old + 1u == (gen + 1u) * nloc) {
            __builtin_amdgcn_fence(__ATOMIC_RELEASE, "agent");
            asm volatile("s_waitcnt vmcnt(0)" ::: "memory");
            const unsigned og = xb_add(&bar[XB_TOP], 1u);
            const unsigned tg = og / nx;
            if (og + 1u == (tg + 1u) * nx) xb_add(&bar[XB_TOPGEN], 1u);
            else XB_SPIN(xb_ld(&bar[XB_TOPGEN]) == tg, bar);
            __builtin_amdgcn_fence(__ATOMIC_ACQUIRE, "agent");
            xb_add(&bar[XB_XGEN(b.x)], 1u);
            asm volatile("s_waitcnt vmcnt(0)" ::: "memory");
        } else {
            XB_SPIN(xb_ld(&bar[XB_XGEN(b.x)]) == gen, bar);
            __builtin_amdgcn_fence(__ATOMIC_ACQUIRE, "agent");
            asm volatile("s_waitcnt vmcnt(0)" ::: "memory");
        }
    }
    __syncthreads();
}


__global__ void __launch_bounds__(256, 2) fwd_megakernel(Params p) {
  cg::grid_group grid = cg::this_grid();
  __shared__ __attribute__((aligned(16))) char smraw[SMEM_BYTES];
  __shared__ int s_item;
  __shared__ uint4 xb_words;
  if (threadIdx.x == 0) xb_words = make_uint4(0u, 0u, 0u, 0u);
  __syncthreads();
  XcdBarrier xb = xcd_barrier_post((unsigned*)(p.ws + O_BAR), (volatile LAS unsigned*)&xb_words);
  if (p.ws == nullptr) grid.sync();
  for (int l = 0; l < 2; ++l) {
    phase0(p, l, smraw);
    xcd_barrier(xb);
    phase1(p, smraw);
    if (PROBE == 2) phase1(p, smraw);
    xcd_barrier(xb);
    if (PROBE == 1) { for (int q = 0; q < 7; ++q) xcd_barrier(xb); }
    for (int it = bidx(); it < 32 + 256; it += gridDim.x) {
      if (it < 32) compress_tile(p, it >> 4, it & 15, smraw);
      else rwkv_prep(p, l, it - 32, smraw);
    }
    xcd_barrier(xb);
    {
      int* cnt = (int*)(p.ws + O_CNT) + l;
      if (bidx() < 128) rwkv_scan(p, bidx(), smraw);
      if (gridDim.x < 256) {
        for (int it = bidx() + 128; it < 128; it += gridDim.x) rwkv_scan(p, it, smraw);
      }
      while (true) {
        if (tidx() == 0) s_item = atomicAdd(cnt, 1);
        __syncthreads();
        const int item = s_item;
        __syncthreads();
        if (item >= 1024 + 512) break;
        if (PROBE == 4) { if (item < 1024) nsa_item(p, item, smraw, false); else swa_item(p, l, item - 1024, smraw, false); }
        if (item < 1024) nsa_item(p, item, smraw);
        else swa_item(p, l, item - 1024, smraw);
      }
    }
    xcd_barrier(xb);
    rwkv_post(p, l);
    xcd_barrier(xb);
    phase5(p, l, smraw);
    if (PROBE == 3) phase5(p, l, smraw);
    xcd_barrier(xb);
    phase6(p, l, smraw);
    xcd_barrier(xb);
  }
  rmsnorm_rows(p.out, p.in[28], nullptr, p.out);
}

extern "C" void kernel_launch(void* const* d_in, const int* in_sizes, int n_in, void* d_out, int out_size, void* d_ws,
                              size_t ws_size, hipStream_t stream) {
  static int grid_blocks = 0;
  if (!grid_blocks) {
    int dev = 0, cus = 0, per_cu = 0;
    hipGetDevice(&dev);
    hipDeviceGetAttribute(&cus, hipDeviceAttributeMultiprocessorCount, dev);
    hipOccupancyMaxActiveBlocksPerMultiprocessor(&per_cu, fwd_megakernel, 256, 0);
    if (per_cu > 2) per_cu = 2;
    grid_blocks = cus * per_cu;
  }
  if (ws_size < WS_TOTAL || grid_blocks < 128) {
    fprintf(stderr, "workspace too small or grid too small: %zu < %zu, grid %d\n", ws_size, (size_t)WS_TOTAL, grid_blocks);
    return;
  }
  Params p{};
  for (int i = 0; i < 29; ++i) p.in[i] = (const float*)d_in[i];
  p.out = (float*)d_out;
  p.ws = (char*)d_ws;
  hipMemsetAsync((char*)d_ws + O_BAR, 0, 16384, stream);
  void* args[] = {&p};
  hipError_t e = hipLaunchCooperativeKernel((void*)fwd_megakernel, dim3(grid_blocks), dim3(256), args, 0, stream);
  if (e != hipSuccess) fprintf(stderr, "cooperative launch failed: %s (grid %d)\n", hipGetErrorString(e), grid_blocks);
}
```

Before: 2.135 ms.

## Restructure GEMM pipeline, XCD-aware tiling, split-K compress, finer RWKV scan and prep

Makes several unrelated changes at once. The GEMM core now double-buffers global loads in two register sets, and GEMM tiles are assigned per XCD so tiles sharing operands stay on one die's L2. The compression GEMM is split four ways along K with a scratch reduction and an atomic last-arriver epilogue, and RWKV prep and scan work is cut into finer items, with the scan using producer/consumer wavefronts and triple buffering. It also swaps tanh and the decay math for cheaper approximations, batches the rwkv_post loads, reorders the phase5 GEMMs through a scratch buffer, and rounds the grid to a multiple of 8. These trade extra scratch traffic, atomics and small numerical differences for more parallelism and better cache locality.

```diff
diff --git a/kernel.hip b/kernel.hip
--- a/kernel.hip
+++ b/kernel.hip
@@ -66,6 +66,27 @@
 constexpr int SMEM_BYTES = 73728;
 constexpr int LDT = 72;
 
+#define G_LOAD(P, ao_, bo_) do { const long ao__ = (ao_); const int bo__ = (bo_); \
+  P##a0 = *(const uint4*)(a0 + ao__); P##a1 = *(const uint4*)(a1 + ao__); P##a2 = *(const uint4*)(a2 + ao__); P##a3 = *(const uint4*)(a3 + ao__); \
+  P##b0 = *(const uint4*)(b0 + bo__); P##b1 = *(const uint4*)(b1 + bo__); P##b2 = *(const uint4*)(b2 + bo__); P##b3 = *(const uint4*)(b3 + bo__); } while (0)
+#define G_STORE(P, A_, B_) do { bf16_t* A__ = (A_); bf16_t* B__ = (B_); \
+  *(uint4*)(A__ + (wr)*LDT + wc) = P##a0; *(uint4*)(A__ + (wr + 32) * LDT + wc) = P##a1; \
+  *(uint4*)(A__ + (wr + 64) * LDT + wc) = P##a2; *(uint4*)(A__ + (wr + 96) * LDT + wc) = P##a3; \
+  *(uint4*)(B__ + (wr)*LDT + wc) = P##b0; *(uint4*)(B__ + (wr + 32) * LDT + wc) = P##b1; \
+  *(uint4*)(B__ + (wr + 64) * LDT + wc) = P##b2; *(uint4*)(B__ + (wr + 96) * LDT + wc) = P##b3; } while (0)
+DI void g_compute(f32x16 (&acc)[2][2], const bf16_t* A_, const bf16_t* B_) {
+#pragma unroll
+  for (int s = 0; s < 4; ++s) {
+    bf16x8 fa0 = *(const bf16x8*)(A_ + 16 * s);
+    bf16x8 fa1 = *(const bf16x8*)(A_ + 32 * LDT + 16 * s);
+    bf16x8 fb0 = *(const bf16x8*)(B_ + 16 * s);
+    bf16x8 fb1 = *(const bf16x8*)(B_ + 32 * LDT + 16 * s);
+    acc[0][0] = MFMA32(fa0, fb0, acc[0][0]);
+    acc[0][1] = MFMA32(fa0, fb1, acc[0][1]);
+    acc[1][0] = MFMA32(fa1, fb0, acc[1][0]);
+    acc[1][1] = MFMA32(fa1, fb1, acc[1][1]);
+  }
+}
 DI void gemm_core(f32x16 (&acc)[2][2], const bf16_t* a0, const bf16_t* a1, const bf16_t* a2, const bf16_t* a3, long aks,
                   const bf16_t* b0, const bf16_t* b1, const bf16_t* b2, const bf16_t* b3, int KT, bf16_t* sm) {
   const int tid = tidx(), lane = tid & 63, w = tid >> 6, wm = w >> 1, wn = w & 1, h = lane >> 5, r31 = lane & 31;
@@ -78,47 +99,25 @@
     for (int j = 0; j < 2; ++j)
 #pragma unroll
       for (int e = 0; e < 16; ++e) acc[i][j][e] = 0.f;
-  uint4 ra0, ra1, ra2, ra3, rb0, rb1, rb2, rb3;
-  ra0 = *(const uint4*)a0; ra1 = *(const uint4*)a1; ra2 = *(const uint4*)a2; ra3 = *(const uint4*)a3;
-  rb0 = *(const uint4*)b0; rb1 = *(const uint4*)b1; rb2 = *(const uint4*)b2; rb3 = *(const uint4*)b3;
-  __syncthreads();
-  {
-    bf16_t* A_ = As; bf16_t* B_ = Bs;
-    *(uint4*)(A_ + (wr)*LDT + wc) = ra0; *(uint4*)(A_ + (wr + 32) * LDT + wc) = ra1;
-    *(uint4*)(A_ + (wr + 64) * LDT + wc) = ra2; *(uint4*)(A_ + (wr + 96) * LDT + wc) = ra3;
-    *(uint4*)(B_ + (wr)*LDT + wc) = rb0; *(uint4*)(B_ + (wr + 32) * LDT + wc) = rb1;
-    *(uint4*)(B_ + (wr + 64) * LDT + wc) = rb2; *(uint4*)(B_ + (wr + 96) * LDT + wc) = rb3;
-  }
-  __syncthreads();
-  for (int kt = 0; kt < KT; ++kt) {
-    const int cur = kt & 1;
-    if (kt + 1 < KT) {
-      const long ao = (long)(kt + 1) * aks; const int bo = (kt + 1) * 64;
-      ra0 = *(const uint4*)(a0 + ao); ra1 = *(const uint4*)(a1 + ao); ra2 = *(const uint4*)(a2 + ao); ra3 = *(const uint4*)(a3 + ao);
-      rb0 = *(const uint4*)(b0 + bo); rb1 = *(const uint4*)(b1 + bo); rb2 = *(const uint4*)(b2 + bo); rb3 = *(const uint4*)(b3 + bo);
-    }
+  uint4 pa0, pa1, pa2, pa3, pb0, pb1, pb2, pb3, qa0, qa1, qa2, qa3, qb0, qb1, qb2, qb3;
+  G_LOAD(p, 0, 0);
+  G_LOAD(q, aks, 64);
+  __syncthreads();
+  G_STORE(p, As, Bs);
+  __syncthreads();
+  const int aoff = (wm * 64 + r31) * LDT + 8 * h, boff = (wn * 64 + r31) * LDT + 8 * h;
+  for (int kt = 0; kt < KT; kt += 2) {
+    if (kt + 2 < KT) G_LOAD(p, (long)(kt + 2) * aks, (kt + 2) * 64);
     __builtin_amdgcn_sched_barrier(0);
-    const bf16_t* A_ = As + cur * 128 * LDT + (wm * 64 + r31) * LDT + 8 * h;
-    const bf16_t* B_ = Bs + cur * 128 * LDT + (wn * 64 + r31) * LDT + 8 * h;
-#pragma unroll
-    for (int s = 0; s < 4; ++s) {
-      bf16x8 fa0 = *(const bf16x8*)(A_ + 16 * s);
-      bf16x8 fa1 = *(const bf16x8*)(A_ + 32 * LDT + 16 * s);
-      bf16x8 fb0 = *(const bf16x8*)(B_ + 16 * s);
-      bf16x8 fb1 = *(const bf16x8*)(B_ + 32 * LDT + 16 * s);
-      acc[0][0] = MFMA32(fa0, fb0, acc[0][0]);
-      acc[0][1] = MFMA32(fa0, fb1, acc[0][1]);
-      acc[1][0] = MFMA32(fa1, fb0, acc[1][0]);
-      acc[1][1] = MFMA32(fa1, fb1, acc[1][1]);
-    }
+    g_compute(acc, As + aoff, Bs + boff);
     __builtin_amdgcn_sched_barrier(0);
-    if (kt + 1 < KT) {
-      bf16_t* A2 = As + (cur ^ 1) * 128 * LDT; bf16_t* B2 = Bs + (cur ^ 1) * 128 * LDT;
-      *(uint4*)(A2 + (wr)*LDT + wc) = ra0; *(uint4*)(A2 + (wr + 32) * LDT + wc) = ra1;
-      *(uint4*)(A2 + (wr + 64) * LDT + wc) = ra2; *(uint4*)(A2 + (wr + 96) * LDT + wc) = ra3;
-      *(uint4*)(B2 + (wr)*LDT + wc) = rb0; *(uint4*)(B2 + (wr + 32) * LDT + wc) = rb1;
-      *(uint4*)(B2 + (wr + 64) * LDT + wc) = rb2; *(uint4*)(B2 + (wr + 96) * LDT + wc) = rb3;
-    }
+    G_STORE(q, As + 128 * LDT, Bs + 128 * LDT);
+    __syncthreads();
+    if (kt + 3 < KT) G_LOAD(q, (long)(kt + 3) * aks, (kt + 3) * 64);
+    __builtin_amdgcn_sched_barrier(0);
+    g_compute(acc, As + 128 * LDT + aoff, Bs + 128 * LDT + boff);
+    __builtin_amdgcn_sched_barrier(0);
+    if (kt + 2 < KT) G_STORE(p, As, Bs);
     __syncthreads();
   }
 }
@@ -128,6 +127,20 @@
   const bf16_t* a0 = A + (long)(m0 + wr) * lda + wc;
   const bf16_t* b0 = Bt + (long)(n0 + wr) * ldb + wc;
   gemm_core(acc, a0, a0 + 32 * lda, a0 + 64 * lda, a0 + 96 * lda, 64, b0, b0 + 32 * ldb, b0 + 64 * ldb, b0 + 96 * ldb, K >> 6, sm);
+}
+
+
+template <int NT, int CS>
+DI bool xcd_tile(int round, int& mt, int& nt) {
+  const int xcd = bidx() & 7, local = bidx() >> 3, nlocal = gridDim.x >> 3;
+  const int q = local + round * nlocal;
+  if (q >= 16 * NT) return false;
+  const int rg = q / (8 * NT), rem = q - rg * 8 * NT;
+  const int cg = rem / (8 * CS), rem2 = rem - cg * 8 * CS;
+  const int c = rem2 >> 3, r = rem2 & 7;
+  mt = xcd + 8 * (rg * 8 + r);
+  nt = cg * CS + c;
+  return true;
 }
 
 struct TJob { const float* src; int ld; int mode; bf16_t* dst; int ldd; int ntn; int ntk; };
@@ -237,6 +250,7 @@
       kc[(bg * 128 + 127) * 64 + d] = 0; vct[(bg * 64 + d) * 128 + 127] = 0;
     }
     if (gtid == 0) { ((int*)(p.ws + O_CNT))[l] = 0; }
+    if (gtid < 32) { ((int*)(p.ws + O_CNT))[8 + gtid] = 0; }
   }
   {
     const int lane = tidx() & 63, gw = bidx() * 4 + (tidx() >> 6), nw = gridDim.x * 4;
@@ -260,8 +274,9 @@
   bf16_t* hb = (bf16_t*)(p.ws + O_H);
   bf16_t* vt = (bf16_t*)(p.ws + O_VT);
   const int lane = tidx() & 63, w = tidx() >> 6, wm = w >> 1, wn = w & 1, h = lane >> 5, r31 = lane & 31;
-  for (int tile = bidx(); tile < 128 * 30; tile += gridDim.x) {
-    const int mt = tile / 30, nt = tile % 30;
+  for (int round = 0;; ++round) {
+    int mt, nt;
+    if (!xcd_tile<30, 6>(round, mt, nt)) break;
     f32x16 acc[2][2];
     gemm_plain(acc, xn, 1024, mt * 128, wta, 1024, nt * 128, 1024, sm);
     const int which = (nt == 7) ? 0 : (nt == 9) ? 1 : (nt == 17) ? 2 : -1;
@@ -295,7 +310,8 @@
   }
 }
 
-DI void compress_tile(const Params& p, int which, int mt, char* smraw) {
+DI void compress_tile(const Params& p, int item, char* smraw, int* s_flag) {
+  const int ks = item & 3, mt = (item >> 2) & 15, which = item >> 6;
   bf16_t* sm = (bf16_t*)smraw;
   const bf16_t* hb = (const bf16_t*)(p.ws + O_H);
   const bf16_t* w1t = (const bf16_t*)(p.ws + (which ? O_W1V : O_W1K));
@@ -309,11 +325,27 @@
   for (int i = 0; i < 4; ++i) {
     int m = mt * 128 + wr + 32 * i; if (m >= 2032) m = 0;
     const int b = m / 254, rem = m - b * 254, n = rem >> 1, g = rem & 1;
-    ap[i] = hb + ((size_t)(b * 2048 + 16 * n)) * HS + col0 + g * 64 + wc;
-  }
-  const bf16_t* b0 = w1t + (size_t)wr * 2048 + wc;
+    ap[i] = hb + ((size_t)(b * 2048 + 16 * n + 8 * ks)) * HS + col0 + g * 64 + wc;
+  }
+  const bf16_t* b0 = w1t + (size_t)wr * 2048 + wc + ks * 512;
   f32x16 acc[2][2];
-  gemm_core(acc, ap[0], ap[1], ap[2], ap[3], HS, b0, b0 + 32 * 2048, b0 + 64 * 2048, b0 + 96 * 2048, 32, sm);
+  gemm_core(acc, ap[0], ap[1], ap[2], ap[3], HS, b0, b0 + 32 * 2048, b0 + 64 * 2048, b0 + 96 * 2048, 8, sm);
+  float4* scr = (float4*)(p.ws + O_YR) + (size_t)((which * 16 + mt) * 4) * 4096;
+#pragma unroll
+  for (int i = 0; i < 2; ++i)
+#pragma unroll
+    for (int j = 0; j < 2; ++j)
+#pragma unroll
+      for (int q = 0; q < 4; ++q)
+        scr[(size_t)ks * 4096 + ((i * 2 + j) * 4 + q) * 256 + tid] = make_float4(acc[i][j][4 * q], acc[i][j][4 * q + 1], acc[i][j][4 * q + 2], acc[i][j][4 * q + 3]);
+  __threadfence();
+  __syncthreads();
+  if (tid == 0) *s_flag = atomicAdd((int*)(p.ws + O_CNT) + 8 + which * 16 + mt, 1);
+  __syncthreads();
+  const bool last = (*s_flag == 3);
+  __syncthreads();
+  if (!last) return;
+  __threadfence();
   bf16_t* Hs = sm;
 #pragma unroll
   for (int i = 0; i < 2; ++i)
@@ -322,9 +354,16 @@
       const int n = wn * 64 + 32 * j + r31;
       const float bias = peb[n];
 #pragma unroll
-      for (int e = 0; e < 16; ++e) {
-        const int r = wm * 64 + 32 * i + crow(e, h);
-        Hs[r * 136 + n] = f2bf(siluf_(acc[i][j][e] + bias));
+      for (int q = 0; q < 4; ++q) {
+        const int o = ((i * 2 + j) * 4 + q) * 256 + tid;
+        const float4 p0 = scr[o], p1 = scr[4096 + o], p2 = scr[2 * 4096 + o], p3 = scr[3 * 4096 + o];
+        const float v0 = ((p0.x + p1.x) + p2.x) + p3.x, v1 = ((p0.y + p1.y) + p2.y) + p3.y;
+        const float v2 = ((p0.z + p1.z) + p2.z) + p3.z, v3 = ((p0.w + p1.w) + p2.w) + p3.w;
+        const int r = wm * 64 + 32 * i + 8 * q + 4 * h;
+        Hs[(r + 0) * 136 + n] = f2bf(siluf_(v0 + bias));
+        Hs[(r + 1) * 136 + n] = f2bf(siluf_(v1 + bias));
+        Hs[(r + 2) * 136 + n] = f2bf(siluf_(v2 + bias));
+        Hs[(r + 3) * 136 + n] = f2bf(siluf_(v3 + bias));
       }
     }
   __syncthreads();
@@ -365,10 +404,10 @@
   bf16_t* A2 = A1 + 64 * LDT;
   bf16_t* A3 = A2 + 64 * LDT;
   const int tid = tidx(), lane = tid & 63, w = tid >> 6, h = lane >> 5, r31 = lane & 31;
-  const int T0 = item * 64;
+  const int T0 = item * 32;
   const float* mu = p.in[11] + l * 896;
   __syncthreads();
-  for (int idx = tid; idx < 64 * 16; idx += 256) {
+  for (int idx = tid; idx < 32 * 16; idx += 256) {
     const int tok = idx >> 4, c8 = idx & 15;
     const size_t m = (size_t)(T0 + tok);
     const uint4 z = *(const uint4*)(hb + m * HS + C_WD + c8 * 8);
@@ -381,14 +420,14 @@
       const float m0 = mu[768 + c8 * 8 + 2 * e], m1 = mu[768 + c8 * 8 + 2 * e + 1];
       float x0 = bflo(zz[e]), x1 = bfhi(zz[e]);
       x0 = x0 + (bflo(pp[e]) - x0) * m0; x1 = x1 + (bfhi(pp[e]) - x1) * m1;
-      if (c8 < 8) { x0 = tanhf(x0); x1 = tanhf(x1); }
+      if (c8 < 8) { x0 = 1.f - 2.f / (__expf(2.f * x0) + 1.f); x1 = 1.f - 2.f / (__expf(2.f * x1) + 1.f); }
       oo[e] = pack2(x0, x1);
     }
     bf16_t* dst = (c8 < 8) ? (A1 + tok * LDT + c8 * 8) : (A2 + tok * LDT + (c8 - 8) * 8);
     *(uint4*)dst = make_uint4(oo[0], oo[1], oo[2], oo[3]);
   }
   if (l == 1) {
-    for (int idx = tid; idx < 64 * 32; idx += 256) {
+    for (int idx = tid; idx < 32 * 32; idx += 256) {
       const int tok = idx >> 5, c8 = idx & 31;
       const size_t m = (size_t)(T0 + tok);
       const uint4 z = *(const uint4*)(hb + m * HS + C_V + c8 * 8);
@@ -417,8 +456,8 @@
   bf16_t* vf = (bf16_t*)(p.ws + O_VF);
   bf16_t* pr = (bf16_t*)(p.ws + O_PR);
   float* bon = (float*)(p.ws + O_BON);
-#pragma unroll 1
-  for (int tt = 0; tt < 2; ++tt) {
+  {
+    const int tt = 0;
     const int tokl = 32 * tt + r31;
     const size_t m = (size_t)(T0 + tokl);
     const bool first = (((T0 + tokl) & 2047) == 0);
@@ -505,11 +544,8 @@
           const float qr = (e & 1) ? bfhi(pru) : bflo(pru), qk = (e & 1) ? bfhi(pku) : bflo(pku), qv = (e & 1) ? bfhi(pvu) : bflo(pvu);
           xr = xr + (qr - xr) * mu[cc]; xk = xk + (qk - xk) * mu[256 + cc]; xv = xv + (qv - xv) * mu[512 + cc];
           const float wl = w0[cc] + aw[i];
-          const float sp = -wl;
-          const float spv = (sp > 20.f) ? sp : log1pf(__expf(sp));
-          const float wlog = -spv - 0.5f;
-          const float ew = __expf(wlog);
-          const float u = -expm1f(-ew);
+          const float ew = 0.60653065971f * sigmoidf_(wl);
+          const float u = ew * (1.f - ew * 0.5f * (1.f - ew * (1.f / 3.f) * (1.f - ew * 0.25f * (1.f - ew * 0.2f * (1.f - ew * (1.f / 6.f) * (1.f - ew * (1.f / 7.f) * (1.f - ew * 0.125f)))))));
           const float a = sigmoidf_(a0[cc] + aa[i]);
           if (l == 1) {
             const float vfirst = (e & 1) ? bfhi(vfu) : bflo(vfu);
@@ -546,73 +582,106 @@
 }
 DI float row16_sum(float x) { x = dpp_add(x, 0); x = dpp_add(x, 1); x = dpp_add(x, 2); x = dpp_add(x, 3); return x; }
 
+DI void scan_put(const uint4& g, int idx, float* dstbase) {
+  const int e0 = idx * 8; const int arr = (e0 % 384) >> 6;
+  float f[8] = {bflo(g.x), bfhi(g.x), bflo(g.y), bfhi(g.y), bflo(g.z), bfhi(g.z), bflo(g.w), bfhi(g.w)};
+  if (arr == 1) {
+#pragma unroll
+    for (int e = 0; e < 8; ++e) f[e] = 1.f - f[e];
+  }
+  *(float4*)(dstbase + e0) = make_float4(f[0], f[1], f[2], f[3]);
+  *(float4*)(dstbase + e0 + 4) = make_float4(f[4], f[5], f[6], f[7]);
+}
 DI void rwkv_scan(const Params& p, int item, char* smraw) {
-  const int rg = item & 3, hd = (item >> 2) & 3, b = item >> 4;
+  const int rg = item & 7, hd = (item >> 3) & 3, b = item >> 5;
   float* stage = (float*)smraw;
   const bf16_t* pr = (const bf16_t*)(p.ws + O_PR) + ((size_t)((b * 4 + hd) * 2048)) * 384;
   bf16_t* yr = (bf16_t*)(p.ws + O_YR);
-  const int tid = tidx(), row = tid >> 4, kq = tid & 15;
+  const int tid = tidx(), row = (tid >> 4) & 7, kq = tid & 15;
+  const bool comp = tid < 128;
+  const int st_ = tid & 127;
   fv2 S01 = {0.f, 0.f}, S23 = {0.f, 0.f};
-  uint4 g0, g1, g2;
-  g0 = *(const uint4*)(pr + (size_t)(tid)*8); g1 = *(const uint4*)(pr + (size_t)(tid + 256) * 8); g2 = *(const uint4*)(pr + (size_t)(tid + 512) * 8);
+  uint4 g[6];
   __syncthreads();
   __builtin_amdgcn_s_setprio(3);
-  auto put = [&](const uint4& g, int idx, float* dstbase) {
-    const int e0 = idx * 8; const int arr = (e0 % 384) >> 6;
-    float f[8] = {bflo(g.x), bfhi(g.x), bflo(g.y), bfhi(g.y), bflo(g.z), bfhi(g.z), bflo(g.w), bfhi(g.w)};
-    if (arr == 1) {
-#pragma unroll
-      for (int e = 0; e < 8; ++e) f[e] = 1.f - f[e];
-    }
-    *(float4*)(dstbase + e0) = make_float4(f[0], f[1], f[2], f[3]);
-    *(float4*)(dstbase + e0 + 4) = make_float4(f[4], f[5], f[6], f[7]);
-  };
-  put(g0, tid, stage); put(g1, tid + 256, stage); put(g2, tid + 512, stage);
-  __syncthreads();
+  if (!comp) {
+#pragma unroll
+    for (int c0 = 0; c0 < 2; ++c0) {
+#pragma unroll
+      for (int i = 0; i < 6; ++i) g[i] = *(const uint4*)(pr + (size_t)c0 * 16 * 384 + (size_t)(st_ + 128 * i) * 8);
+#pragma unroll
+      for (int i = 0; i < 6; ++i) scan_put(g[i], st_ + 128 * i, stage + c0 * 16 * 384);
+    }
+#pragma unroll
+    for (int i = 0; i < 6; ++i) g[i] = *(const uint4*)(pr + (size_t)2 * 16 * 384 + (size_t)(st_ + 128 * i) * 8);
+  }
+  __syncthreads();
+  float4 Pr0, Pw0, Pk0, Pa0, Pb0, Pr1, Pw1, Pk1, Pa1, Pb1; float Pv0, Pv1;
+  {
+    const float* sp = stage + 4 * kq; const float* vp = stage + 3 * 64 + 8 * rg + row;
+    Pr0 = *(const float4*)(sp + 0 * 64); Pw0 = *(const float4*)(sp + 1 * 64); Pk0 = *(const float4*)(sp + 2 * 64); Pa0 = *(const float4*)(sp + 4 * 64); Pb0 = *(const float4*)(sp + 5 * 64); Pv0 = vp[0];
+    sp += 384; vp += 384;
+    Pr1 = *(const float4*)(sp + 0 * 64); Pw1 = *(const float4*)(sp + 1 * 64); Pk1 = *(const float4*)(sp + 2 * 64); Pa1 = *(const float4*)(sp + 4 * 64); Pb1 = *(const float4*)(sp + 5 * 64); Pv1 = vp[0];
+  }
+  int cur = 0;
   for (int ch = 0; ch < 128; ++ch) {
-    const int cur = ch & 1;
-    if (ch + 1 < 128) {
-      const bf16_t* src = pr + (size_t)(ch + 1) * 16 * 384;
-      g0 = *(const uint4*)(src + (size_t)(tid)*8); g1 = *(const uint4*)(src + (size_t)(tid + 256) * 8); g2 = *(const uint4*)(src + (size_t)(tid + 512) * 8);
-    }
-    const float* st = stage + cur * 16 * 384 + 4 * kq;
-    const float* sv = stage + cur * 16 * 384 + 3 * 64 + 16 * rg + row;
-    float ykeep = 0.f;
-    float4 r4 = *(const float4*)(st + 0 * 64), w4 = *(const float4*)(st + 1 * 64), k4 = *(const float4*)(st + 2 * 64);
-    float4 a4 = *(const float4*)(st + 4 * 64), b4 = *(const float4*)(st + 5 * 64);
-    float v = sv[0];
-#pragma unroll
-    for (int s = 0; s < 16; ++s) {
-      const float4 cr = r4, cw = w4, ck = k4, ca = a4, cb = b4; const float cv = v;
-      if (s < 15) {
-        const float* sp = st + (s + 1) * 384;
-        r4 = *(const float4*)(sp + 0 * 64); w4 = *(const float4*)(sp + 1 * 64); k4 = *(const float4*)(sp + 2 * 64);
-        a4 = *(const float4*)(sp + 4 * 64); b4 = *(const float4*)(sp + 5 * 64);
-        v = sv[(s + 1) * 384];
-      }
-      const fv2 a01 = {ca.x, ca.y}, a23 = {ca.z, ca.w}, w01 = {cw.x, cw.y}, w23 = {cw.z, cw.w};
-      const fv2 k01 = {ck.x, ck.y}, k23 = {ck.z, ck.w}, b01 = {cb.x, cb.y}, b23 = {cb.z, cb.w};
-      const fv2 r01 = {cr.x, cr.y}, r23 = {cr.z, cr.w};
-      const fv2 vv = {cv, cv};
-      fv2 pa = S01 * a01; pa = __builtin_elementwise_fma(S23, a23, pa);
-      float sa = pa.x + pa.y;
-      const fv2 t01 = __builtin_elementwise_fma(S01, w01, vv * k01);
-      const fv2 t23 = __builtin_elementwise_fma(S23, w23, vv * k23);
-      sa = row16_sum(sa);
-      const fv2 sav = {sa, sa};
-      S01 = __builtin_elementwise_fma(sav, b01, t01);
-      S23 = __builtin_elementwise_fma(sav, b23, t23);
-      fv2 py = S01 * r01; py = __builtin_elementwise_fma(S23, r23, py);
-      float y = py.x + py.y;
-      y = row16_sum(y);
-      ykeep = (kq == s) ? y : ykeep;
-    }
-    if (ch + 1 < 128) {
-      float* dst = stage + (cur ^ 1) * 16 * 384;
-      put(g0, tid, dst); put(g1, tid + 256, dst); put(g2, tid + 512, dst);
-    }
-    yr[((size_t)(b * 2048 + ch * 16 + kq)) * 256 + hd * 64 + 16 * rg + row] = f2bf(ykeep);
+    if (comp) {
+      int nxt = cur + 1; if (nxt == 3) nxt = 0;
+      const float* st = stage + cur * 16 * 384 + 4 * kq;
+      const float* sv = stage + cur * 16 * 384 + 3 * 64 + 8 * rg + row;
+      const float* stn = stage + nxt * 16 * 384 + 4 * kq;
+      const float* svn = stage + nxt * 16 * 384 + 3 * 64 + 8 * rg + row;
+      float ykeep = 0.f, yp = 0.f;
+#pragma unroll
+      for (int s = 0; s < 16; ++s) {
+        float4 cr, cw, ck, ca, cb; float cv;
+        if (s & 1) { cr = Pr1; cw = Pw1; ck = Pk1; ca = Pa1; cb = Pb1; cv = Pv1; }
+        else { cr = Pr0; cw = Pw0; ck = Pk0; ca = Pa0; cb = Pb0; cv = Pv0; }
+        {
+          const float* sp = (s < 14) ? (st + (s + 2) * 384) : (stn + (s - 14) * 384);
+          const float* vp = (s < 14) ? (sv + (s + 2) * 384) : (svn + (s - 14) * 384);
+          if (s & 1) { Pr1 = *(const float4*)(sp + 0 * 64); Pw1 = *(const float4*)(sp + 1 * 64); Pk1 = *(const float4*)(sp + 2 * 64); Pa1 = *(const float4*)(sp + 4 * 64); Pb1 = *(const float4*)(sp + 5 * 64); Pv1 = vp[0]; }
+          else { Pr0 = *(const float4*)(sp + 0 * 64); Pw0 = *(const float4*)(sp + 1 * 64); Pk0 = *(const float4*)(sp + 2 * 64); Pa0 = *(const float4*)(sp + 4 * 64); Pb0 = *(const float4*)(sp + 5 * 64); Pv0 = vp[0]; }
+        }
+        const fv2 a01 = {ca.x, ca.y}, a23 = {ca.z, ca.w}, w01 = {cw.x, cw.y}, w23 = {cw.z, cw.w};
+        const fv2 k01 = {ck.x, ck.y}, k23 = {ck.z, ck.w}, b01 = {cb.x, cb.y}, b23 = {cb.z, cb.w};
+        const fv2 r01 = {cr.x, cr.y}, r23 = {cr.z, cr.w};
+        const fv2 vv = {cv, cv};
+        fv2 pa = S01 * a01; pa = __builtin_elementwise_fma(S23, a23, pa);
+        float sa = pa.x + pa.y;
+        const fv2 t01 = __builtin_elementwise_fma(S01, w01, vv * k01);
+        const fv2 t23 = __builtin_elementwise_fma(S23, w23, vv * k23);
+        if (s > 0) {
+          sa = dpp_add(sa, 0); yp = dpp_add(yp, 0); sa = dpp_add(sa, 1); yp = dpp_add(yp, 1);
+          sa = dpp_add(sa, 2); yp = dpp_add(yp, 2); sa = dpp_add(sa, 3); yp = dpp_add(yp, 3);
+          ykeep = (kq == s - 1) ? yp : ykeep;
+        } else {
+          sa = row16_sum(sa);
+        }
+        const fv2 sav = {sa, sa};
+        S01 = __builtin_elementwise_fma(sav, b01, t01);
+        S23 = __builtin_elementwise_fma(sav, b23, t23);
+        fv2 py = S01 * r01; py = __builtin_elementwise_fma(S23, r23, py);
+        yp = py.x + py.y;
+      }
+      yp = row16_sum(yp);
+      ykeep = (kq == 15) ? yp : ykeep;
+      yr[((size_t)(b * 2048 + ch * 16 + kq)) * 256 + hd * 64 + 8 * rg + row] = f2bf(ykeep);
+    } else {
+      if (ch + 2 < 128) {
+        int nb = cur + 2; if (nb >= 3) nb -= 3;
+        float* dst = stage + nb * 16 * 384;
+#pragma unroll
+        for (int i = 0; i < 6; ++i) scan_put(g[i], st_ + 128 * i, dst);
+      }
+      if (ch + 3 < 128) {
+        const bf16_t* src = pr + (size_t)(ch + 3) * 16 * 384;
+#pragma unroll
+        for (int i = 0; i < 6; ++i) g[i] = *(const uint4*)(src + (size_t)(st_ + 128 * i) * 8);
+      }
+    }
     __syncthreads();
+    cur = (cur == 2) ? 0 : cur + 1;
   }
   __builtin_amdgcn_s_setprio(0);
   __syncthreads();
@@ -886,24 +955,33 @@
 }
 
 DI void rwkv_post(const Params& p, int l) {
-  const int lane = tidx() & 63, w = tidx() >> 6;
+  const int lane = tidx() & 63, hd = tidx() >> 6;
   const bf16_t* yr = (const bf16_t*)(p.ws + O_YR);
   const bf16_t* pr = (const bf16_t*)(p.ws + O_PR);
   const float* bon = (const float*)(p.ws + O_BON);
   bf16_t* hw = (bf16_t*)(p.ws + O_H);
-  const float* lnw = p.in[19] + l * 256; const float* lnb = p.in[20] + l * 256;
-  for (int it = bidx(); it < NTOK; it += gridDim.x) {
-    const size_t m = (size_t)it; const int hd = w;
-    const int b = it >> 11, t = it & 2047;
-    const float y = bf2f(yr[m * 256 + hd * 64 + lane]);
-    const float mean = wave_sum(y) * (1.f / 64.f);
-    const float dlt = y - mean;
-    const float var = wave_sum(dlt * dlt) * (1.f / 64.f);
-    const float v = bf2f(pr[((size_t)((b * 4 + hd) * 2048 + t)) * 384 + 3 * 64 + lane]);
-    float o = dlt * rsqrtf(var + 64e-5f) * lnw[hd * 64 + lane] + lnb[hd * 64 + lane] + bon[m * 4 + hd] * v;
-    bf16_t* zp = hw + m * HS + C_CZ + hd * 64 + lane;
-    o *= siluf_(bf2f(*zp));
-    *zp = f2bf(o);
+  const float lw = p.in[19][l * 256 + hd * 64 + lane], lb = p.in[20][l * 256 + hd * 64 + lane];
+  for (int it = bidx(); it < NTOK / 8; it += gridDim.x) {
+    float y[8], v[8], z[8], bo[8];
+#pragma unroll
+    for (int q = 0; q < 8; ++q) {
+      const size_t m = (size_t)it * 8 + q;
+      const int b = (int)(m >> 11), t = (int)(m & 2047);
+      y[q] = bf2f(yr[m * 256 + hd * 64 + lane]);
+      v[q] = bf2f(pr[((size_t)((b * 4 + hd) * 2048 + t)) * 384 + 3 * 64 + lane]);
+      z[q] = bf2f(hw[m * HS + C_CZ + hd * 64 + lane]);
+      bo[q] = bon[m * 4 + hd];
+    }
+#pragma unroll
+    for (int q = 0; q < 8; ++q) {
+      const size_t m = (size_t)it * 8 + q;
+      const float mean = wave_sum(y[q]) * (1.f / 64.f);
+      const float dlt = y[q] - mean;
+      const float var = wave_sum(dlt * dlt) * (1.f / 64.f);
+      float o = dlt * rsqrtf(var + 64e-5f) * lw + lb + bo[q] * v[q];
+      o *= siluf_(z[q]);
+      hw[m * HS + C_CZ + hd * 64 + lane] = f2bf(o);
+    }
   }
 }
 
@@ -916,8 +994,9 @@
   bf16_t* mixed = (bf16_t*)(p.ws + O_PR);
   const float* bm = p.in[3] + l * 3072;
   const int lane = tidx() & 63, w = tidx() >> 6, wm = w >> 1, wn = w & 1, h = lane >> 5, r31 = lane & 31;
-  for (int tile = bidx(); tile < 128 * 8; tile += gridDim.x) {
-    const int mt = tile >> 3, nt = tile & 7;
+  for (int round = 0;; ++round) {
+    int mt, nt;
+    if (!xcd_tile<8, 8>(round, mt, nt)) break;
     unsigned mxp[2][2][8];
 #pragma unroll
     for (int i = 0; i < 2; ++i)
@@ -925,30 +1004,39 @@
       for (int j = 0; j < 2; ++j)
 #pragma unroll
         for (int e = 0; e < 8; ++e) mxp[i][j][e] = 0u;
+    uint4* scr = (uint4*)(p.ws + O_PR + (size_t)NTOK * 1024 * 2) + (size_t)bidx() * 2048 + tidx();
 #pragma unroll 1
     for (int br = 0; br < 3; ++br) {
       const int zc = (br == 0) ? C_AZ : (br == 1) ? C_BZ : C_CZ;
       const int kof = (br == 0) ? 0 : (br == 1) ? 512 : 768;
       const int kk = (br == 0) ? 512 : 256;
       f32x16 acc[2][2];
+      gemm_plain(acc, hb + zc, HS, mt * 128, wtp + kof, 1024, nt * 128, kk, sm);
+#pragma unroll
+      for (int i = 0; i < 2; ++i)
+#pragma unroll
+        for (int j = 0; j < 2; ++j) {
+          scr[((i * 2 + j) * 2 + 0) * 256] = make_uint4(pack2(acc[i][j][0], acc[i][j][1]), pack2(acc[i][j][2], acc[i][j][3]), pack2(acc[i][j][4], acc[i][j][5]), pack2(acc[i][j][6], acc[i][j][7]));
+          scr[((i * 2 + j) * 2 + 1) * 256] = make_uint4(pack2(acc[i][j][8], acc[i][j][9]), pack2(acc[i][j][10], acc[i][j][11]), pack2(acc[i][j][12], acc[i][j][13]), pack2(acc[i][j][14], acc[i][j][15]));
+        }
       gemm_plain(acc, xn, 1024, mt * 128, wtm + (size_t)br * 1024 * 1024, 1024, nt * 128, 1024, sm);
-      unsigned gt[2][2][8];
 #pragma unroll
       for (int i = 0; i < 2; ++i)
 #pragma unroll
         for (int j = 0; j < 2; ++j) {
           const float bias = bm[br * 1024 + nt * 128 + wn * 64 + 32 * j + r31];
 #pragma unroll
-          for (int e = 0; e < 8; ++e) gt[i][j][e] = pack2(sigmoidf_(acc[i][j][2 * e] + bias), sigmoidf_(acc[i][j][2 * e + 1] + bias));
-        }
-      gemm_plain(acc, hb + zc, HS, mt * 128, wtp + kof, 1024, nt * 128, kk, sm);
-#pragma unroll
-      for (int i = 0; i < 2; ++i)
-#pragma unroll
-        for (int j = 0; j < 2; ++j)
-#pragma unroll
-          for (int e = 0; e < 8; ++e)
-            mxp[i][j][e] = pack2(bflo(mxp[i][j][e]) + bflo(gt[i][j][e]) * acc[i][j][2 * e], bfhi(mxp[i][j][e]) + bfhi(gt[i][j][e]) * acc[i][j][2 * e + 1]);
+          for (int hh = 0; hh < 2; ++hh) {
+            const uint4 pv = scr[((i * 2 + j) * 2 + hh) * 256];
+            const unsigned pw[4] = {pv.x, pv.y, pv.z, pv.w};
+#pragma unroll
+            for (int e = 0; e < 4; ++e) {
+              const int ee = hh * 4 + e;
+              mxp[i][j][ee] = pack2(bflo(mxp[i][j][ee]) + sigmoidf_(acc[i][j][2 * ee] + bias) * bflo(pw[e]),
+                                    bfhi(mxp[i][j][ee]) + sigmoidf_(acc[i][j][2 * ee + 1] + bias) * bfhi(pw[e]));
+            }
+          }
+        }
     }
 #pragma unroll
     for (int i = 0; i < 2; ++i)
@@ -970,8 +1058,9 @@
   const bf16_t* wto = (const bf16_t*)(p.ws + O_WTO);
   const float* xin = (l == 0) ? p.in[0] : p.out;
   const int lane = tidx() & 63, w = tidx() >> 6, wm = w >> 1, wn = w & 1, h = lane >> 5, r31 = lane & 31;
-  for (int tile = bidx(); tile < 128 * 8; tile += gridDim.x) {
-    const int mt = tile >> 3, nt = tile & 7;
+  for (int round = 0;; ++round) {
+    int mt, nt;
+    if (!xcd_tile<8, 8>(round, mt, nt)) break;
     f32x16 acc[2][2];
     gemm_plain(acc, mixed, 1024, mt * 128, wto, 1024, nt * 128, 1024, sm);
 #pragma unroll
@@ -1070,22 +1159,20 @@
   if (p.ws == nullptr) grid.sync();
   for (int l = 0; l < 2; ++l) {
     phase0(p, l, smraw);
+    if (PROBE == 6) phase0(p, l, smraw);
     xcd_barrier(xb);
     phase1(p, smraw);
     if (PROBE == 2) phase1(p, smraw);
     xcd_barrier(xb);
     if (PROBE == 1) { for (int q = 0; q < 7; ++q) xcd_barrier(xb); }
-    for (int it = bidx(); it < 32 + 256; it += gridDim.x) {
-      if (it < 32) compress_tile(p, it >> 4, it & 15, smraw);
-      else rwkv_prep(p, l, it - 32, smraw);
+    for (int it = bidx(); it < 128 + 512; it += gridDim.x) {
+      if (it < 128) compress_tile(p, it, smraw, &s_item);
+      else rwkv_prep(p, l, it - 128, smraw);
     }
     xcd_barrier(xb);
     {
       int* cnt = (int*)(p.ws + O_CNT) + l;
-      if (bidx() < 128) rwkv_scan(p, bidx(), smraw);
-      if (gridDim.x < 256) {
-        for (int it = bidx() + 128; it < 128; it += gridDim.x) rwkv_scan(p, it, smraw);
-      }
+      for (int it = bidx(); it < 256; it += gridDim.x) { rwkv_scan(p, it, smraw); if (PROBE == 5) rwkv_scan(p, it, smraw); }
       while (true) {
         if (tidx() == 0) s_item = atomicAdd(cnt, 1);
         __syncthreads();
@@ -1104,6 +1191,7 @@
     if (PROBE == 3) phase5(p, l, smraw);
     xcd_barrier(xb);
     phase6(p, l, smraw);
+    if (PROBE == 8 && l == 0) phase6(p, l, smraw);
     xcd_barrier(xb);
   }
   rmsnorm_rows(p.out, p.in[28], nullptr, p.out);
@@ -1118,7 +1206,7 @@
     hipDeviceGetAttribute(&cus, hipDeviceAttributeMultiprocessorCount, dev);
     hipOccupancyMaxActiveBlocksPerMultiprocessor(&per_cu, fwd_megakernel, 256, 0);
     if (per_cu > 2) per_cu = 2;
-    grid_blocks = cus * per_cu;
+    grid_blocks = (cus * per_cu) & ~7;
   }
   if (ws_size < WS_TOTAL || grid_blocks < 128) {
     fprintf(stderr, "workspace too small or grid too small: %zu < %zu, grid %d\n", ws_size, (size_t)WS_TOTAL, grid_blocks);
```

Result: faster. 2.021 ms (-5.3%).
